# Optimization experiments

Measured on AMD Instinct MI355X. Metric: run time of the kernel, lower is better.

The kernel has to match this reference:

```python
"""Bidirectional hybrid encoder block: parallel short gated convolution and multi-head latent attention.

One pre-norm residual layer followed by a final RMSNorm.
  h  = RMSNorm(x)
  z  = h @ W_in        single combined projection whose columns are split into
                       [conv B | conv C | conv h | q_a | kv_a | k_rope | gate_A | gate_B]
  A  = B * conv3_centred(C * h_conv)                         (short gated conv, 2048 ch)
  Bm = MLA(q_a, kv_a, k_rope)  (low-rank q / kv, decoupled rotary key, no mask)
  y_n = branch_n @ W_branch[n]                               (each branch -> D_MODEL)
  m  = sigmoid(gate_A) * y_A + sigmoid(gate_B) * y_B         (per-channel gates)
  x  = x + m @ W_out
  x  = x + SwiGLU(RMSNorm(x))
  out = RMSNorm(x)
Inputs : x (BATCH, SEQ, D_MODEL) f32, positions (BATCH, SEQ) int32, per-layer weights
         stacked along a leading DEPTH axis.
Output : (BATCH, SEQ, D_MODEL)
"""
import math
import jax, jax.numpy as jnp
from jax import lax

D_MODEL = 4096
BATCH = 4
SEQ = 4096
DEPTH = 1

CONV_DIM = D_MODEL // 2
CONV_WIDTH = 3
N_HEADS = 16
QK_NOPE_DIM = 128
QK_ROPE_DIM = 64
V_HEAD_DIM = 128
QK_HEAD_DIM = QK_NOPE_DIM + QK_ROPE_DIM
Q_LORA_RANK = 1024
KV_LORA_RANK = 512
N_BRANCHES = 2
D_FF = ((8 * D_MODEL // 3 + 255) // 256) * 256
ROPE_THETA = 10000.0
RMS_EPS = 1e-6
Q_BLOCK = 128
SOFTMAX_SCALE = 1.0 / math.sqrt(QK_HEAD_DIM)

IN_SPLITS = (CONV_DIM, CONV_DIM, CONV_DIM, Q_LORA_RANK, KV_LORA_RANK, QK_ROPE_DIM,
             N_BRANCHES * D_MODEL)
IN_COLS = CONV_DIM * 3 + Q_LORA_RANK + KV_LORA_RANK + QK_ROPE_DIM + N_BRANCHES * D_MODEL


def split_columns(z, widths):
    parts = []
    start = 0
    for wdt in widths:
        parts.append(z[..., start:start + wdt])
        start += wdt
    return parts


def rms_norm(x, g):
    xf = x.astype(jnp.float32)
    inv = lax.rsqrt(jnp.mean(xf * xf, axis=-1, keepdims=True) + RMS_EPS)
    return (xf * inv * g.astype(jnp.float32)).astype(x.dtype)


def centred_short_conv(u, w):
    up = jnp.pad(u, ((0, 0), (1, 1), (0, 0)))
    return up[:, :-2] * w[0] + up[:, 1:-1] * w[1] + up[:, 2:] * w[2]


def rotary(t, cos, sin):
    half = t.shape[-1] // 2
    t1, t2 = t[..., :half], t[..., half:]
    return jnp.concatenate([t1 * cos - t2 * sin, t1 * sin + t2 * cos], axis=-1)


def mla_attention(q_nope, q_rope, k_nope, k_rope, v):
    b, s, h, _ = q_nope.shape
    nblk = s // Q_BLOCK

    def to_blocks(t):
        return jnp.swapaxes(t.reshape((b, nblk, Q_BLOCK) + t.shape[2:]), 0, 1)

    def block(qs):
        qn, qr = qs
        sc = jnp.einsum('bqhd,bkhd->bhqk', qn, k_nope).astype(jnp.float32)
        sc = sc + jnp.einsum('bqhr,bkr->bhqk', qr, k_rope).astype(jnp.float32)
        p = jax.nn.softmax(sc * SOFTMAX_SCALE, axis=-1).astype(v.dtype)
        return jnp.einsum('bhqk,bkhd->bqhd', p, v)

    out = lax.map(block, (to_blocks(q_nope), to_blocks(q_rope)))
    return jnp.swapaxes(out, 0, 1).reshape(b, s, h * V_HEAD_DIM)


def setup_inputs(seed: int = 0) -> dict:
    key = jax.random.key(seed)
    ks = jax.random.split(key, 20)

    def w(k, shape, fan_in):
        return jax.random.normal(k, shape, jnp.float32) * (fan_in ** -0.5)

    def gain(k, shape):
        return 1.0 + 0.02 * jax.random.normal(k, shape, jnp.float32)

    x = jax.random.normal(ks[0], (BATCH, SEQ, D_MODEL), jnp.float32)
    positions = (jnp.arange(SEQ, dtype=jnp.int32)[None, :]
                 + jax.random.randint(ks[1], (BATCH, 1), 0, 1024, dtype=jnp.int32))
    return {
        "x": x,
        "positions": positions,
        "g_mix": gain(ks[2], (DEPTH, D_MODEL)),
        "w_in": w(ks[3], (DEPTH, D_MODEL, IN_COLS), D_MODEL),
        "b_gate": 0.01 * jax.random.normal(ks[4], (DEPTH, N_BRANCHES * D_MODEL), jnp.float32),
        "conv_w": w(ks[5], (DEPTH, CONV_WIDTH, CONV_DIM), CONV_WIDTH),
        "g_q_a": gain(ks[6], (DEPTH, Q_LORA_RANK)),
        "w_q_b": w(ks[7], (DEPTH, Q_LORA_RANK, N_HEADS * QK_HEAD_DIM), Q_LORA_RANK),
        "g_kv_a": gain(ks[8], (DEPTH, KV_LORA_RANK)),
        "w_kv_b": w(ks[9], (DEPTH, KV_LORA_RANK, N_HEADS * (QK_NOPE_DIM + V_HEAD_DIM)), KV_LORA_RANK),
        "w_branch": w(ks[10], (DEPTH, N_BRANCHES, CONV_DIM, D_MODEL), CONV_DIM),
        "w_out": w(ks[11], (DEPTH, D_MODEL, D_MODEL), D_MODEL),
        "g_ffn": gain(ks[12], (DEPTH, D_MODEL)),
        "w_ffn_gate": w(ks[13], (DEPTH, D_MODEL, D_FF), D_MODEL),
        "w_ffn_up": w(ks[14], (DEPTH, D_MODEL, D_FF), D_MODEL),
        "w_ffn_down": w(ks[15], (DEPTH, D_FF, D_MODEL), D_FF),
        "g_final": gain(ks[16], (D_MODEL,)),
    }


def reference(x, positions, g_mix, w_in, b_gate, conv_w, g_q_a, w_q_b, g_kv_a, w_kv_b,
              w_branch, w_out, g_ffn, w_ffn_gate, w_ffn_up, w_ffn_down, g_final):
    b, s, d = x.shape
    dt = x.dtype
    inv_freq = ROPE_THETA ** (-jnp.arange(0, QK_ROPE_DIM, 2, dtype=jnp.float32) / QK_ROPE_DIM)
    ang = positions.astype(jnp.float32)[..., None] * inv_freq[None, None, :]
    cos, sin = jnp.cos(ang).astype(dt), jnp.sin(ang).astype(dt)

    for l in range(DEPTH):
        h = rms_norm(x, g_mix[l])
        z = h @ w_in[l]
        c_b, c_c, c_h, q_a, kv_a, k_rope, z_gate = split_columns(z, IN_SPLITS)

        y_a = c_b * centred_short_conv(c_c * c_h, conv_w[l])

        q = (rms_norm(q_a, g_q_a[l]) @ w_q_b[l]).reshape(b, s, N_HEADS, QK_HEAD_DIM)
        q_nope, q_rope = q[..., :QK_NOPE_DIM], q[..., QK_NOPE_DIM:]
        q_rope = rotary(q_rope, cos[:, :, None, :], sin[:, :, None, :])
        kv = (rms_norm(kv_a, g_kv_a[l]) @ w_kv_b[l]).reshape(b, s, N_HEADS, QK_NOPE_DIM + V_HEAD_DIM)
        k_nope, v = kv[..., :QK_NOPE_DIM], kv[..., QK_NOPE_DIM:]
        k_rope = rotary(k_rope, cos, sin)
        y_b = mla_attention(q_nope, q_rope, k_nope, k_rope, v)

        y_br = jnp.einsum('nbsc,ncd->bsnd', jnp.stack([y_a, y_b], axis=0), w_branch[l])
        gates = jax.nn.sigmoid((z_gate + b_gate[l]).astype(jnp.float32)).astype(dt)
        merged = jnp.sum(gates.reshape(b, s, N_BRANCHES, d) * y_br, axis=2)
        x = x + merged @ w_out[l]

        h2 = rms_norm(x, g_ffn[l])
        x = x + (jax.nn.silu(h2 @ w_ffn_gate[l]) * (h2 @ w_ffn_up[l])) @ w_ffn_down[l]

    return rms_norm(x, g_final)
```

## Files before the change

### kernel.hip

```cpp
#include <hip/hip_runtime.h>
#include <hip/hip_bf16.h>
#include <cstdio>
#include <cstdint>

#ifndef PROBE_DUP
#define PROBE_DUP -1
#endif
#define DUP(k) (PROBE_DUP == (k) ? 2 : 1)
#ifndef MK_PER_PHASE
#define MK_PER_PHASE 0
#endif

namespace pg8 {
#define PG8_LAS __attribute__((address_space(3)))
typedef unsigned short bf16_t;
typedef short bf16x8 __attribute__((ext_vector_type(8)));
typedef float f32x4 __attribute__((ext_vector_type(4)));
typedef float f32x2 __attribute__((ext_vector_type(2)));
typedef unsigned u32x4 __attribute__((ext_vector_type(4)));
constexpr int BM = 256, BK = 64, HALF = 128, HTB = HALF * BK * 2, STAGE_BYTES = 8 * HTB, NXCD = 8, WGM = 8;

__host__ __device__ __forceinline__ int lds_byte(int r, int c) { const int st = (r >> 4) * 2 + (c >> 5), rr = r & 15, cc = c & 31, ob = rr * 64 + cc * 2; return st * 1024 + (ob ^ (((ob >> 9) & 1) << 5)); }
__host__ __device__ __forceinline__ void stage_rc(int b, int& R, int& C) { const int st = b / 1024, sb = b % 1024, swz = sb ^ (((sb >> 9) & 1) << 5); R = (st >> 1) * 16 + swz / 64; C = (st & 1) * 32 + (swz % 64) / 2; }
__host__ __device__ __forceinline__ int perm32(int rho) { const int n = rho >> 4, i = rho & 15; return 8 * (i >> 2) + 4 * n + (i & 3); }

struct Unit { int pm, pn; };
struct Gemm { const bf16_t* A; const bf16_t* Bt; int M, N, K, lda, ldb; };

struct StaticOrder {
    int nM, nN, nwg, G, c, wgm;
    __host__ __device__ void init(int M, int N, int G_, int c_, int wgm_ = WGM) { nM = M / BM; nN = N / BM; nwg = nM * nN; G = G_; c = c_; wgm = wgm_; }
    __host__ __device__ bool next(int i, Unit& u) const {
        const long L = (long)i * G + c; if (L >= nwg) return false;
        int wgid = (int)L; { const int q = nwg / NXCD, r = nwg % NXCD, xcd = wgid % NXCD, off = wgid / NXCD; wgid = (xcd < r ? xcd * (q + 1) : r * (q + 1) + (xcd - r) * q) + off; }
        const int nig = wgm * nN, gid = wgid / nig, fm = gid * wgm, gsz = (nM - fm) < wgm ? (nM - fm) : wgm;
        u.pm = fm + ((wgid % nig) % gsz); u.pn = (wgid % nig) / gsz; return true;
    }
    __device__ __forceinline__ void a_ready(const Unit&) const {}
    __device__ __forceinline__ void done(const Unit&) const {}
};

__device__ __forceinline__ unsigned cvt_pk_bf16(float lo, float hi) { unsigned r; asm volatile("v_cvt_pk_bf16_f32 %0, %1, %2" : "=v"(r) : "v"(lo), "v"(hi)); return r; }
__device__ __forceinline__ unsigned pk4_fp8(float a, float b, float c, float d) { int w = __builtin_amdgcn_cvt_pk_fp8_f32(a, b, 0, false); w = __builtin_amdgcn_cvt_pk_fp8_f32(c, d, w, true); return (unsigned)w; }
typedef unsigned u32x2 __attribute__((ext_vector_type(2)));
__device__ __forceinline__ float bf_lo(unsigned w) { return __uint_as_float(w << 16); }
__device__ __forceinline__ float bf_hi(unsigned w) { return __uint_as_float(w & 0xffff0000u); }
__device__ __forceinline__ float sigmoidf_fast(float v) { return __builtin_amdgcn_rcpf(1.0f + __expf(-v)); }

typedef f32x4 Acc[2][2][4][2];

__device__ __forceinline__ void store_tile_bf16(const Acc& acc, bf16_t* base, int ldc, int row0, int col0, float sc = 1.0f) {
#pragma unroll
    for (int ai = 0; ai < 2; ++ai)
#pragma unroll
        for (int m = 0; m < 4; ++m) { bf16_t* rowp = base + (size_t)(row0 + ai * HALF + m * 16) * ldc + col0;
#pragma unroll
            for (int bj = 0; bj < 2; ++bj) { const f32x4 v0 = acc[ai][bj][m][0] * sc, v1 = acc[ai][bj][m][1] * sc;
                u32x4 w; w.x = cvt_pk_bf16(v0[0], v0[1]); w.y = cvt_pk_bf16(v0[2], v0[3]); w.z = cvt_pk_bf16(v1[0], v1[1]); w.w = cvt_pk_bf16(v1[2], v1[3]);
                *(u32x4*)(rowp + bj * HALF) = w; } }
}

struct EpiZ {
    static constexpr bool PERM = true, HAS_MID = false; static constexpr int NST = 16;
    bf16_t *zc, *zs, *zg, *zr;
    __device__ __forceinline__ void operator()(const Acc& acc, const Unit& u, int wr, int wc, int fr, int fq) const {
        const int pn = u.pn; bf16_t* base; int ldc, colt;
        if (pn < 24) { base = zc; ldc = 6144; colt = pn * 256; }
        else if (pn < 30) { base = zs; ldc = 1536; colt = (pn - 24) * 256; }
        else { base = zr; ldc = 256; colt = 0; }
        store_tile_bf16(acc, base, ldc, u.pm * BM + wr * 64 + fr, colt + wc * 32 + 8 * fq);
    }
};
struct EpiG8 {
    static constexpr bool PERM = true, HAS_MID = false; static constexpr int NST = 16;
    unsigned char* zg; float sc;
    __device__ __forceinline__ void operator()(const Acc& acc, const Unit& u, int, int, int, int) const {
        int tz = threadIdx.x; asm volatile("" : "+v"(tz));
        const int wid_ = tz >> 6, lane_ = tz & 63, wr = wid_ >> 2, wc = wid_ & 3, fr = lane_ & 15, fq = lane_ >> 4;
        unsigned char* zb = zg + (size_t)(u.pm * BM + wr * 64 + fr) * 8192 + u.pn * 256 + wc * 32 + 8 * fq;
#pragma unroll
        for (int ai = 0; ai < 2; ++ai)
#pragma unroll
            for (int m = 0; m < 4; ++m)
#pragma unroll
                for (int bj = 0; bj < 2; ++bj) { const f32x4 v0 = acc[ai][bj][m][0] * sc, v1 = acc[ai][bj][m][1] * sc;
                    u32x2 w; w.x = pk4_fp8(v0[0], v0[1], v0[2], v0[3]); w.y = pk4_fp8(v1[0], v1[1], v1[2], v1[3]);
                    *(u32x2*)(zb + (size_t)(ai * HALF + m * 16) * 8192 + bj * HALF) = w; }
    }
};
struct EpiZ8 {
    static constexpr bool PERM = true, HAS_MID = false; static constexpr int NST = 16;
    bf16_t *zg, *zs, *zr; float sc;
    __device__ __forceinline__ void operator()(const Acc& acc, const Unit& u, int, int, int, int) const {
        int tz = threadIdx.x; asm volatile("" : "+v"(tz));
        const int wid_ = tz >> 6, lane_ = tz & 63, wr = wid_ >> 2, wc = wid_ & 3, fr = lane_ & 15, fq = lane_ >> 4;
        const int pn = u.pn; bf16_t* base; int ldc, colt;
        if (pn < 6) { base = zs; ldc = 1536; colt = pn * 256; }
        else { base = zr; ldc = 256; colt = 0; }
        store_tile_bf16(acc, base, ldc, u.pm * BM + wr * 64 + fr, colt + wc * 32 + 8 * fq, sc);
    }
};
struct EpiBf16 {
    static constexpr bool PERM = true, HAS_MID = false; static constexpr int NST = 16;
    bf16_t* O; int ldc; float sc;
    __device__ __forceinline__ void operator()(const Acc& acc, const Unit& u, int wr, int wc, int fr, int fq) const {
        store_tile_bf16(acc, O, ldc, u.pm * BM + wr * 64 + fr, u.pn * BM + wc * 32 + 8 * fq, sc);
    }
};
struct EpiQ {
    static constexpr bool PERM = true, HAS_MID = false; static constexpr int NST = 16;
    unsigned char* Q8; const float* cs; float sc;
    __device__ __forceinline__ void operator()(const Acc& acc, const Unit& u, int wr, int wc, int fr, int fq) const {
        const int row0 = u.pm * BM + wr * 64 + fr;
        if (u.pn < 8) {
#pragma unroll
            for (int ai = 0; ai < 2; ++ai)
#pragma unroll
                for (int m = 0; m < 4; ++m) { unsigned char* rowp = Q8 + (size_t)(row0 + ai * HALF + m * 16) * 3072 + wc * 32 + 8 * fq;
#pragma unroll
                    for (int bj = 0; bj < 2; ++bj) { const f32x4 v0 = acc[ai][bj][m][0] * sc, v1 = acc[ai][bj][m][1] * sc;
                        u32x2 w; w.x = pk4_fp8(v0[0], v0[1], v0[2], v0[3]); w.y = pk4_fp8(v1[0], v1[1], v1[2], v1[3]);
                        *(u32x2*)(rowp + (2 * u.pn + bj) * 192) = w; } }
            return; }
        const int head = 4 * (u.pn - 8) + wc, i0 = 8 * fq;
#pragma unroll
        for (int ai = 0; ai < 2; ++ai)
#pragma unroll
            for (int m = 0; m < 4; ++m) { const int row = row0 + ai * HALF + m * 16;
                const f32x4* cp = (const f32x4*)(cs + (size_t)row * 64 + i0 * 2);
                const f32x4 c01 = cp[0], c23 = cp[1], c45 = cp[2], c67 = cp[3];
                const f32x4 a0 = acc[ai][0][m][0] * sc, a1 = acc[ai][0][m][1] * sc, b0 = acc[ai][1][m][0] * sc, b1 = acc[ai][1][m][1] * sc;
                float o1[8], o2[8];
                o1[0] = a0[0] * c01[0] - b0[0] * c01[1]; o2[0] = a0[0] * c01[1] + b0[0] * c01[0];
                o1[1] = a0[1] * c01[2] - b0[1] * c01[3]; o2[1] = a0[1] * c01[3] + b0[1] * c01[2];
                o1[2] = a0[2] * c23[0] - b0[2] * c23[1]; o2[2] = a0[2] * c23[1] + b0[2] * c23[0];
                o1[3] = a0[3] * c23[2] - b0[3] * c23[3]; o2[3] = a0[3] * c23[3] + b0[3] * c23[2];
                o1[4] = a1[0] * c45[0] - b1[0] * c45[1]; o2[4] = a1[0] * c45[1] + b1[0] * c45[0];
                o1[5] = a1[1] * c45[2] - b1[1] * c45[3]; o2[5] = a1[1] * c45[3] + b1[1] * c45[2];
                o1[6] = a1[2] * c67[0] - b1[2] * c67[1]; o2[6] = a1[2] * c67[1] + b1[2] * c67[0];
                o1[7] = a1[3] * c67[2] - b1[3] * c67[3]; o2[7] = a1[3] * c67[3] + b1[3] * c67[2];
                u32x2 w1, w2;
                w1.x = pk4_fp8(o1[0], o1[1], o1[2], o1[3]); w1.y = pk4_fp8(o1[4], o1[5], o1[6], o1[7]);
                w2.x = pk4_fp8(o2[0], o2[1], o2[2], o2[3]); w2.y = pk4_fp8(o2[4], o2[5], o2[6], o2[7]);
                unsigned char* rowp = Q8 + (size_t)row * 3072 + head * 192 + 128 + i0;
                *(u32x2*)rowp = w1; *(u32x2*)(rowp + 32) = w2; }
    }
};
struct EpiKV {
    static constexpr bool PERM = true, HAS_MID = false; static constexpr int NST = 16;
    unsigned char* K8n; unsigned char* V8T; float sc;
    __device__ __forceinline__ void operator()(const Acc& acc, const Unit& u, int wr, int wc, int fr, int fq) const {
        const int row0 = u.pm * BM + wr * 64 + fr, c0 = wc * 32 + 8 * fq;
        const int q = fr & 3; const unsigned sel = (unsigned)q | ((unsigned)(4 + q) << 8) | 0x0c0c0000u;
        unsigned char* vt = V8T + ((size_t)(((u.pm >> 4) * 16 + u.pn) * 64 + (u.pm & 15) * 4 + wr) * 128 + c0 + q) * 64 + 4 * (fr >> 2);
#pragma unroll
        for (int ai = 0; ai < 2; ++ai)
#pragma unroll
            for (int m = 0; m < 4; ++m) { const size_t row = (size_t)(row0 + ai * HALF + m * 16);
                { const f32x4 v0 = acc[ai][0][m][0] * sc, v1 = acc[ai][0][m][1] * sc; u32x2 w; w.x = pk4_fp8(v0[0], v0[1], v0[2], v0[3]); w.y = pk4_fp8(v1[0], v1[1], v1[2], v1[3]);
                  *(u32x2*)(K8n + row * 2048 + u.pn * 128 + c0) = w; }
#pragma unroll
                for (int n = 0; n < 2; ++n) { const f32x4 v = acc[ai][1][m][n] * sc; const int W = (int)pk4_fp8(v[0], v[1], v[2], v[3]);
                    const unsigned x0 = (unsigned)__builtin_amdgcn_update_dpp(0, W, 0x00, 0xF, 0xF, true), x1 = (unsigned)__builtin_amdgcn_update_dpp(0, W, 0x55, 0xF, 0xF, true);
                    const unsigned x2 = (unsigned)__builtin_amdgcn_update_dpp(0, W, 0xAA, 0xF, 0xF, true), x3 = (unsigned)__builtin_amdgcn_update_dpp(0, W, 0xFF, 0xF, 0xF, true);
                    const unsigned t01 = __builtin_amdgcn_perm(x1, x0, sel), t23 = __builtin_amdgcn_perm(x3, x2, sel);
                    *(unsigned*)(vt + (size_t)(ai * 2) * (128 * 64) + (4 * n) * 64 + 16 * m) = __builtin_amdgcn_perm(t23, t01, 0x05040100u); } }
    }
};
struct EpiGate {
    static constexpr bool PERM = true, HAS_MID = true; static constexpr int NST = 8;
    static constexpr int KSW = 32;
    static constexpr float SB = 2048.0f;
    const unsigned char* zg; const float* bg; bf16_t* O;
#define F8(w, i) __builtin_amdgcn_cvt_f32_fp8((int)(w), i)
    __device__ __forceinline__ static float pre(float z, float b) { return fminf(fmaxf(z + b, -40.f), 40.f); }
    __device__ __forceinline__ static float ratio(float za, float ba, float zb, float bb) { return SB * (1.0f + __expf(-pre(zb, bb))) * __builtin_amdgcn_rcpf(1.0f + __expf(-pre(za, ba))); }
    __device__ __forceinline__ static float sg(float z, float b) { return (1.0f / SB) * __builtin_amdgcn_rcpf(1.0f + __expf(-pre(z, b))); }
    __device__ __forceinline__ void mid(Acc& acc, const Unit& u, int, int, int, int) const {
        int tz = threadIdx.x; asm volatile("" : "+v"(tz));
        const int wid_ = tz >> 6, lane_ = tz & 63, wr = wid_ >> 2, wc = wid_ & 3, fr = lane_ & 15, fq = lane_ >> 4;
        const int row0 = u.pm * BM + wr * 64 + fr, col0 = u.pn * BM + wc * 32 + 8 * fq;
#pragma unroll
        for (int bj = 0; bj < 2; ++bj) { const int col = col0 + bj * HALF;
            const f32x4 bA0 = *(const f32x4*)(bg + col), bA1 = *(const f32x4*)(bg + col + 4), bB0 = *(const f32x4*)(bg + 4096 + col), bB1 = *(const f32x4*)(bg + 4096 + col + 4);
#pragma unroll
            for (int ai = 0; ai < 2; ++ai) { u32x2 ga[4], gb[4];
#pragma unroll
                for (int m = 0; m < 4; ++m) { const unsigned char* rp = zg + (size_t)(row0 + ai * HALF + m * 16) * 8192 + col; ga[m] = *(const u32x2*)rp; gb[m] = *(const u32x2*)(rp + 4096); }
                asm volatile("s_waitcnt vmcnt(0)" ::: "memory");
#pragma unroll
                for (int m = 0; m < 4; ++m) { const u32x2 a = ga[m], b = gb[m]; f32x4 r0, r1;
                    r0[0] = ratio(F8(a.x, 0), bA0[0], F8(b.x, 0), bB0[0]); r0[1] = ratio(F8(a.x, 1), bA0[1], F8(b.x, 1), bB0[1]);
                    r0[2] = ratio(F8(a.x, 2), bA0[2], F8(b.x, 2), bB0[2]); r0[3] = ratio(F8(a.x, 3), bA0[3], F8(b.x, 3), bB0[3]);
                    r1[0] = ratio(F8(a.y, 0), bA1[0], F8(b.y, 0), bB1[0]); r1[1] = ratio(F8(a.y, 1), bA1[1], F8(b.y, 1), bB1[1]);
                    r1[2] = ratio(F8(a.y, 2), bA1[2], F8(b.y, 2), bB1[2]); r1[3] = ratio(F8(a.y, 3), bA1[3], F8(b.y, 3), bB1[3]);
                    acc[ai][bj][m][0] *= r0; acc[ai][bj][m][1] *= r1; }
                asm volatile("" ::: "memory"); }
            asm volatile("" ::: "memory"); }
    }
    __device__ __forceinline__ void operator()(const Acc& acc, const Unit& u, int wr, int wc, int fr, int fq) const {
        const int row0 = u.pm * BM + wr * 64 + fr, col0 = u.pn * BM + wc * 32 + 8 * fq;
#pragma unroll
        for (int bj = 0; bj < 2; ++bj) { const int col = col0 + bj * HALF;
            u32x2 gb[2][4];
#pragma unroll
            for (int ai = 0; ai < 2; ++ai)
#pragma unroll
                for (int m = 0; m < 4; ++m) gb[ai][m] = *(const u32x2*)(zg + (size_t)(row0 + ai * HALF + m * 16) * 8192 + 4096 + col);
            const f32x4 bB0 = *(const f32x4*)(bg + 4096 + col), bB1 = *(const f32x4*)(bg + 4096 + col + 4);
            asm volatile("s_waitcnt vmcnt(0)" ::: "memory");
#pragma unroll
            for (int ai = 0; ai < 2; ++ai)
#pragma unroll
                for (int m = 0; m < 4; ++m) { const size_t row = (size_t)(row0 + ai * HALF + m * 16); const u32x2 b = gb[ai][m];
                    const f32x4 v0 = acc[ai][bj][m][0], v1 = acc[ai][bj][m][1];
                    u32x4 w;
                    w.x = cvt_pk_bf16(v0[0] * sg(F8(b.x, 0), bB0[0]), v0[1] * sg(F8(b.x, 1), bB0[1]));
                    w.y = cvt_pk_bf16(v0[2] * sg(F8(b.x, 2), bB0[2]), v0[3] * sg(F8(b.x, 3), bB0[3]));
                    w.z = cvt_pk_bf16(v1[0] * sg(F8(b.y, 0), bB1[0]), v1[1] * sg(F8(b.y, 1), bB1[1]));
                    w.w = cvt_pk_bf16(v1[2] * sg(F8(b.y, 2), bB1[2]), v1[3] * sg(F8(b.y, 3), bB1[3]));
                    *(u32x4*)(O + row * 4096 + col) = w; } }
    }
};
struct EpiResF32 {
    static constexpr bool PERM = false, HAS_MID = false; static constexpr int NST = 8;
    const float* base; float* out; int ldc;
    __device__ __forceinline__ void operator()(const Acc& acc, const Unit& u, int wr, int wc, int fr, int fq) const {
        const int row0 = u.pm * BM + wr * 64 + fr, col0 = u.pn * BM + wc * 32 + 4 * fq;
#pragma unroll
        for (int ai = 0; ai < 2; ++ai) { f32x4 b[4][2][2];
#pragma unroll
            for (int m = 0; m < 4; ++m) { const size_t off = (size_t)(row0 + ai * HALF + m * 16) * ldc + col0;
#pragma unroll
                for (int bj = 0; bj < 2; ++bj)
#pragma unroll
                    for (int n = 0; n < 2; ++n) b[m][bj][n] = *(const f32x4*)(base + off + bj * HALF + n * 16); }
            asm volatile("" ::: "memory");
#pragma unroll
            for (int m = 0; m < 4; ++m) { const size_t off = (size_t)(row0 + ai * HALF + m * 16) * ldc + col0;
#pragma unroll
                for (int bj = 0; bj < 2; ++bj)
#pragma unroll
                    for (int n = 0; n < 2; ++n) *(f32x4*)(out + off + bj * HALF + n * 16) = b[m][bj][n] + acc[ai][bj][m][n]; }
            asm volatile("" ::: "memory"); }
    }
};
struct EpiRes1 {
    static constexpr bool PERM = true, HAS_MID = false; static constexpr int NST = 8;
    const float* base; bf16_t* xb; float* slots; int ldc;
    __device__ __forceinline__ void operator()(const Acc& acc, const Unit& u, int wr, int wc, int fr, int fq) const {
        const int row0 = u.pm * BM + wr * 64 + fr, col0 = u.pn * BM + wc * 32 + 8 * fq;
#pragma unroll
        for (int ai = 0; ai < 2; ++ai) { f32x4 b[4][2][2];
#pragma unroll
            for (int m = 0; m < 4; ++m) { const size_t off = (size_t)(row0 + ai * HALF + m * 16) * ldc + col0;
#pragma unroll
                for (int bj = 0; bj < 2; ++bj)
#pragma unroll
                    for (int n = 0; n < 2; ++n) b[m][bj][n] = *(const f32x4*)(base + off + bj * HALF + n * 4); }
            asm volatile("" ::: "memory");
#pragma unroll
            for (int m = 0; m < 4; ++m) { const int row = row0 + ai * HALF + m * 16; const size_t off = (size_t)row * ldc + col0; float ss = 0.f;
#pragma unroll
                for (int bj = 0; bj < 2; ++bj) { const f32x4 v0 = b[m][bj][0] + acc[ai][bj][m][0], v1 = b[m][bj][1] + acc[ai][bj][m][1];
                    ss += ((v0[0] * v0[0] + v0[1] * v0[1]) + (v0[2] * v0[2] + v0[3] * v0[3])) + ((v1[0] * v1[0] + v1[1] * v1[1]) + (v1[2] * v1[2] + v1[3] * v1[3]));
                    u32x4 w; w.x = cvt_pk_bf16(v0[0], v0[1]); w.y = cvt_pk_bf16(v0[2], v0[3]); w.z = cvt_pk_bf16(v1[0], v1[1]); w.w = cvt_pk_bf16(v1[2], v1[3]);
                    *(u32x4*)(xb + off + bj * HALF) = w; }
                ss += __shfl_xor(ss, 16); ss += __shfl_xor(ss, 32);
                if (fq == 0) slots[(size_t)row * 64 + 4 * u.pn + wc] = ss; }
            asm volatile("" ::: "memory"); }
    }
};
struct EpiResB {
    static constexpr bool PERM = true, HAS_MID = false; static constexpr int NST = 16;
    bf16_t* xb; int ldc;
    __device__ __forceinline__ void operator()(const Acc& acc, const Unit& u, int wr, int wc, int fr, int fq) const {
        const int row0 = u.pm * BM + wr * 64 + fr, col0 = u.pn * BM + wc * 32 + 8 * fq;
        u32x4 b[2][4][2];
#pragma unroll
        for (int ai = 0; ai < 2; ++ai)
#pragma unroll
            for (int m = 0; m < 4; ++m)
#pragma unroll
                for (int bj = 0; bj < 2; ++bj) b[ai][m][bj] = *(const u32x4*)(xb + (size_t)(row0 + ai * HALF + m * 16) * ldc + col0 + bj * HALF);
        asm volatile("" ::: "memory");
#pragma unroll
        for (int ai = 0; ai < 2; ++ai)
#pragma unroll
            for (int m = 0; m < 4; ++m)
#pragma unroll
                for (int bj = 0; bj < 2; ++bj) { const u32x4 x = b[ai][m][bj]; const f32x4 v0 = acc[ai][bj][m][0], v1 = acc[ai][bj][m][1];
                    u32x4 w; w.x = cvt_pk_bf16(bf_lo(x.x) + v0[0], bf_hi(x.x) + v0[1]); w.y = cvt_pk_bf16(bf_lo(x.y) + v0[2], bf_hi(x.y) + v0[3]);
                    w.z = cvt_pk_bf16(bf_lo(x.z) + v1[0], bf_hi(x.z) + v1[1]); w.w = cvt_pk_bf16(bf_lo(x.w) + v1[2], bf_hi(x.w) + v1[3]);
                    *(u32x4*)(xb + (size_t)(row0 + ai * HALF + m * 16) * ldc + col0 + bj * HALF) = w; }
    }
};
struct EpiSwiGLU {
    static constexpr bool PERM = true, HAS_MID = false; static constexpr int NST = 8;
    bf16_t* O; int ldc; const float* inv;
    __device__ __forceinline__ static float sw(float g, float u) { return g * __builtin_amdgcn_rcpf(1.0f + __expf(-g)) * u; }
    __device__ __forceinline__ void operator()(const Acc& acc, const Unit& u, int wr, int wc, int fr, int fq) const {
        const int row0 = u.pm * BM + wr * 64 + fr, col0 = u.pn * HALF + wc * 32 + 8 * fq;
        float ivs[2][4];
#pragma unroll
        for (int ai = 0; ai < 2; ++ai)
#pragma unroll
            for (int m = 0; m < 4; ++m) ivs[ai][m] = inv[row0 + ai * HALF + m * 16];
        asm volatile("s_waitcnt vmcnt(0)" ::: "memory");
#pragma unroll
        for (int ai = 0; ai < 2; ++ai)
#pragma unroll
            for (int m = 0; m < 4; ++m) { const float iv = ivs[ai][m];
                const f32x4 g0 = acc[ai][0][m][0] * iv, g1 = acc[ai][0][m][1] * iv, u0 = acc[ai][1][m][0] * iv, u1 = acc[ai][1][m][1] * iv;
                u32x4 w;
                w.x = cvt_pk_bf16(sw(g0[0], u0[0]), sw(g0[1], u0[1])); w.y = cvt_pk_bf16(sw(g0[2], u0[2]), sw(g0[3], u0[3]));
                w.z = cvt_pk_bf16(sw(g1[0], u1[0]), sw(g1[1], u1[1])); w.w = cvt_pk_bf16(sw(g1[2], u1[2]), sw(g1[3], u1[3]));
                *(u32x4*)(O + (size_t)(row0 + ai * HALF + m * 16) * ldc + col0) = w; }
    }
};

template <class Epi, class Sched, bool ALIGN_EPI = false, bool SP2 = false, bool RELAX = true, bool FP8 = false, bool MIXED = false, bool SC = false>
__device__ __forceinline__ void gemm_phase(PG8_LAS unsigned char* lds, const Gemm g, const Sched& S, const Epi& E) {
    int tid_ = threadIdx.x; asm volatile("" : "+v"(tid_));
    const int tid = tid_, wid = __builtin_amdgcn_readfirstlane(tid >> 6), lane = tid & 63, wr = wid >> 2, wc = wid & 3, fr = lane & 15, fq = lane >> 4;
    const int K = g.K, nt = K / BK; int tmid = nt / 2; if constexpr (MIXED) tmid = Epi::KSW;
    unsigned voffA, voffB;
    { int R, C; stage_rc(tid * 16, R, C); const int Rb = Epi::PERM ? ((R & ~31) + perm32(R & 31)) : R;
      voffA = (unsigned)(R * g.lda + C) * 2u; voffB = (unsigned)(Rb * g.ldb + C) * 2u; }
    const size_t d64A = (size_t)64 * g.lda * 2, d64B = (size_t)64 * g.ldb * 2;
    const size_t kstep = (size_t)(BK * 2);
    const size_t hsA = (size_t)HALF * g.lda * 2, hsB = (size_t)HALF * g.ldb * 2;
    const size_t tsA = 2 * hsA, tsB = 2 * hsB;
    const unsigned ldsw = (unsigned)wid * 1024u;
    const int aoff = lds_byte(wr * 64 + fr, fq * 8), boff = lds_byte(wc * 32 + fr, fq * 8);
#define PG8_SA(b, h) (((b) * 2 + (h)) * HTB)
#define PG8_SB(b, h) ((4 + (b) * 2 + (h)) * HTB)
#define PG8_STAGE(bufoff, gbase, X) do { _Pragma("unroll") for (int _i = 0; _i < 2; ++_i) \
        __builtin_amdgcn_global_load_lds((const unsigned*)((const char*)(gbase) + _i * d64##X + voff##X), (PG8_LAS unsigned*)(lds + (bufoff) + ldsw + _i * 8192), 16, 0, 0); } while (0)
#define PG8_LDA(dst, b, h) do { _Pragma("unroll") for (int m = 0; m < 4; ++m) _Pragma("unroll") for (int k = 0; k < 2; ++k) dst[m][k] = *(const PG8_LAS bf16x8*)(lds + PG8_SA(b, h) + aoff + m * 2048 + k * 1024); } while (0)
#define PG8_LDB(dst, b, h) do { _Pragma("unroll") for (int n = 0; n < 2; ++n) _Pragma("unroll") for (int k = 0; k < 2; ++k) dst[n][k] = *(const PG8_LAS bf16x8*)(lds + PG8_SB(b, h) + boff + n * 2048 + k * 1024); } while (0)
    typedef long l64x2 __attribute__((ext_vector_type(2)));
    typedef int i32x4 __attribute__((ext_vector_type(4))); typedef int i32x8 __attribute__((ext_vector_type(8)));
#define PG8_MMA(ai, bj, At, Bt, F8) do { __builtin_amdgcn_s_setprio(1); \
        if constexpr (!(F8)) { _Pragma("unroll") for (int k = 0; k < 2; ++k) _Pragma("unroll") for (int m = 0; m < 4; ++m) _Pragma("unroll") for (int n = 0; n < 2; ++n) \
            acc[ai][bj][m][n] = __builtin_amdgcn_mfma_f32_16x16x32_bf16(Bt[n][k], At[m][k], acc[ai][bj][m][n], 0, 0, 0); } \
        else if constexpr (!SC) { _Pragma("unroll") for (int k = 0; k < 2; ++k) _Pragma("unroll") for (int hh = 0; hh < 2; ++hh) _Pragma("unroll") for (int m = 0; m < 4; ++m) _Pragma("unroll") for (int n = 0; n < 2; ++n) \
            acc[ai][bj][m][n] = __builtin_amdgcn_mfma_f32_16x16x32_fp8_fp8(__builtin_bit_cast(l64x2, Bt[n][k])[hh], __builtin_bit_cast(l64x2, At[m][k])[hh], acc[ai][bj][m][n], 0, 0, 0); } \
        else { _Pragma("unroll") for (int m = 0; m < 4; ++m) _Pragma("unroll") for (int n = 0; n < 2; ++n) { \
            const i32x8 b8_ = __builtin_shufflevector(__builtin_bit_cast(i32x4, Bt[n][0]), __builtin_bit_cast(i32x4, Bt[n][1]), 0, 1, 2, 3, 4, 5, 6, 7); \
            const i32x8 a8_ = __builtin_shufflevector(__builtin_bit_cast(i32x4, At[m][0]), __builtin_bit_cast(i32x4, At[m][1]), 0, 1, 2, 3, 4, 5, 6, 7); \
            acc[ai][bj][m][n] = __builtin_amdgcn_mfma_scale_f32_16x16x128_f8f6f4(b8_, a8_, acc[ai][bj][m][n], 0, 0, 0, 0, 0, 0); } } \
        __builtin_amdgcn_s_setprio(0); } while (0)
#define PG8_WAIT_V(n) asm volatile("s_waitcnt vmcnt(" #n ")" ::: "memory")
#define PG8_WAIT_L(n) asm volatile("s_waitcnt lgkmcnt(" #n ")" ::: "memory")
#define PG8_BAR __builtin_amdgcn_s_barrier()
#define PG8_SCHED __builtin_amdgcn_sched_barrier(0)
    Unit cur, nxt; int ui = 0;
    if (!S.next(0, cur)) return;
    Acc acc;
#pragma unroll
    for (int a = 0; a < 2; ++a)
#pragma unroll
        for (int b = 0; b < 2; ++b)
#pragma unroll
            for (int m = 0; m < 4; ++m)
#pragma unroll
                for (int n = 0; n < 2; ++n) acc[a][b][m][n] = (f32x4){0.f, 0.f, 0.f, 0.f};
    bf16x8 At[4][2], B0[2][2], B1[2][2];
    const char* cA = (const char*)g.A + (size_t)cur.pm * tsA; const char* cB = (const char*)g.Bt + (size_t)cur.pn * tsB;
    S.a_ready(cur);
    if constexpr (SP2) {
        PG8_STAGE(PG8_SB(0, 0), cB, B); PG8_STAGE(PG8_SB(0, 1), cB + hsB, B); PG8_STAGE(PG8_SA(0, 0), cA, A); PG8_STAGE(PG8_SA(0, 1), cA + hsA, A);
        if (wr == 1) PG8_BAR;
        PG8_WAIT_V(2); PG8_BAR;
        PG8_STAGE(PG8_SB(1, 0), cB + kstep, B); PG8_STAGE(PG8_SA(1, 0), cA + kstep, A); PG8_STAGE(PG8_SB(1, 1), cB + hsB + kstep, B);
        PG8_WAIT_V(0); PG8_BAR;
    } else {
        PG8_STAGE(PG8_SB(0, 0), cB, B); PG8_STAGE(PG8_SA(0, 0), cA, A); PG8_STAGE(PG8_SB(0, 1), cB + hsB, B); PG8_STAGE(PG8_SA(0, 1), cA + hsA, A);
        if (wr == 1) PG8_BAR;
        PG8_WAIT_V(4); PG8_BAR;
        PG8_STAGE(PG8_SB(1, 0), cB + kstep, B); PG8_STAGE(PG8_SA(1, 0), cA + kstep, A); PG8_STAGE(PG8_SB(1, 1), cB + hsB + kstep, B);
        PG8_WAIT_V(6); PG8_BAR;
    }
    for (;;) {
        const bool has_next = S.next(ui + 1, nxt);
        const char* nA = has_next ? (const char*)g.A + (size_t)nxt.pm * tsA : cA; const char* nB = has_next ? (const char*)g.Bt + (size_t)nxt.pn * tsB : cB;
        static_assert(SP2, "only the two-blocks-per-barrier K-loop is kept");
#define PG8_TRIP(T, WV, F8) do { const int t = (T); const bool last = (t == nt - 2); \
            const char* a1 = cA + (size_t)(t + 1) * kstep; \
            const char* a2 = last ? nA : cA + (size_t)(t + 2) * kstep; const char* b2 = last ? nB : cB + (size_t)(t + 2) * kstep; \
            const char* a3 = a2 + kstep; const char* b3 = b2 + kstep; \
            if (last && has_next) S.a_ready(nxt); \
            if constexpr (Epi::HAS_MID) { if (t == tmid) E.mid(acc, cur, wr, wc, fr, fq); } \
            PG8_LDB(B0, 0, 0); PG8_LDB(B1, 0, 1); PG8_SCHED; PG8_LDA(At, 0, 0); PG8_STAGE(PG8_SA(1, 1), a1 + hsA, A); \
            asm volatile("s_waitcnt vmcnt(%0)" :: "n"(WV) : "memory"); PG8_WAIT_L(0); PG8_BAR; PG8_MMA(0, 0, At, B0, F8); PG8_MMA(0, 1, At, B1, F8); PG8_BAR; PG8_SCHED; \
            PG8_LDA(At, 0, 1); PG8_STAGE(PG8_SB(0, 0), b2, B); PG8_STAGE(PG8_SB(0, 1), b2 + hsB, B); PG8_STAGE(PG8_SA(0, 0), a2, A); \
            asm volatile("s_waitcnt vmcnt(%0)" :: "n"(WV) : "memory"); PG8_WAIT_L(0); PG8_BAR; PG8_MMA(1, 0, At, B0, F8); PG8_MMA(1, 1, At, B1, F8); PG8_BAR; PG8_SCHED; \
            PG8_LDB(B0, 1, 0); PG8_LDB(B1, 1, 1); PG8_SCHED; PG8_LDA(At, 1, 0); PG8_STAGE(PG8_SA(0, 1), a2 + hsA, A); \
            PG8_WAIT_V(8); PG8_WAIT_L(0); PG8_BAR; PG8_MMA(0, 0, At, B0, F8); PG8_MMA(0, 1, At, B1, F8); PG8_BAR; PG8_SCHED; \
            PG8_LDA(At, 1, 1); PG8_STAGE(PG8_SB(1, 0), b3, B); PG8_STAGE(PG8_SB(1, 1), b3 + hsB, B); PG8_STAGE(PG8_SA(1, 0), a3, A); \
            PG8_WAIT_V(8); PG8_WAIT_L(0); PG8_BAR; PG8_MMA(1, 0, At, B0, F8); PG8_MMA(1, 1, At, B1, F8); PG8_BAR; PG8_SCHED; } while (0)
        if constexpr (MIXED) { static_assert(!RELAX && !FP8, "mixed K-loop: plain waits"); for (int tt = 0; tt < Epi::KSW; tt += 2) PG8_TRIP(tt, 8, false); for (int tt = Epi::KSW; tt < nt; tt += 2) PG8_TRIP(tt, 8, true); }
        else if constexpr (RELAX) { PG8_TRIP(0, 8 + Epi::NST, FP8); for (int tt = 2; tt < nt; tt += 2) PG8_TRIP(tt, 8, FP8); }
        else { for (int tt = 0; tt < nt; tt += 2) PG8_TRIP(tt, 8, FP8); }
#undef PG8_TRIP
        if constexpr (ALIGN_EPI) { if (wr == 0) PG8_BAR; }
        E(acc, cur, wr, wc, fr, fq); S.done(cur);
        if (!has_next) break;
#pragma unroll
        for (int a = 0; a < 2; ++a)
#pragma unroll
            for (int b = 0; b < 2; ++b)
#pragma unroll
                for (int m = 0; m < 4; ++m)
#pragma unroll
                    for (int n = 0; n < 2; ++n) acc[a][b][m][n] = (f32x4){0.f, 0.f, 0.f, 0.f};
        cur = nxt; cA = nA; cB = nB; ++ui;
        if constexpr (ALIGN_EPI) { if (wr == 1) PG8_BAR; }
    }
    PG8_WAIT_V(0);
    if constexpr (!ALIGN_EPI) { if (wr == 0) PG8_BAR; }
    PG8_BAR;
#undef PG8_SA
#undef PG8_SB
#undef PG8_STAGE
#undef PG8_LDA
#undef PG8_LDB
#undef PG8_MMA
#undef PG8_WAIT_V
#undef PG8_WAIT_L
#undef PG8_BAR
#undef PG8_SCHED
}
}

namespace mla {
using bf16x8 = __attribute__((ext_vector_type(8))) short;
using s16x4  = __attribute__((ext_vector_type(4))) short;
using f32x16 = __attribute__((ext_vector_type(16))) float;
using u32x4  = __attribute__((ext_vector_type(4))) unsigned;
typedef unsigned short bf16_t;
using u32x2 = __attribute__((ext_vector_type(2))) unsigned;
constexpr int NW = 8, QBLK = 32, KVBLK = 64;
constexpr float SCALE = 0.07216878364870323f;
constexpr float THR = 4.f;
constexpr float PLOG2 = 3.f;
constexpr int SDEPTH = 1;
constexpr int KROW = 200;
constexpr int VROW = 72;
constexpr int SHM_V = 128 * VROW, SHM_K = KVBLK * KROW, NVB = 3, SHM_ATTN = NVB * SHM_V + 2 * SHM_K + NW * 64 * 4;
static_assert(SHM_ATTN <= 131072, "attention LDS fits the ring region");
constexpr int LDQ8 = 3072, LDK8 = 2048, LDKR8 = 64, LDKV = 4096, LDO = 8192;
constexpr float OSC = 64.0f;
#define MLA_KSWZ(row, colB) ((row) * 384 + ((colB) ^ ((((row) >> 1) & 7) << 4)))
#define MLA_SBAR() __builtin_amdgcn_sched_barrier(0)
#define MLA_SBM() __builtin_amdgcn_sched_barrier(0x406)
__device__ __forceinline__ int crow(int r, int hi) { return (r & 3) + 8 * (r >> 2) + 4 * hi; }
__device__ __forceinline__ unsigned cvtpk(float lo, float hi) { unsigned r; asm volatile("v_cvt_pk_bf16_f32 %0, %1, %2" : "=v"(r) : "v"(lo), "v"(hi)); return r; }
__device__ __forceinline__ bf16x8 ld8(const bf16_t* p) { return *reinterpret_cast<const bf16x8*>(p); }

constexpr float THR_L2 = THR * 1.4426950408889634f;
template <bool FIRST> __device__ __forceinline__ void partialSM(f32x16& p0, f32x16& p1, f32x16& mneg, float& alpha) {
  float pmax = p0[0];
#pragma unroll
  for (int r = 1; r < 16; ++r) pmax = fmaxf(pmax, p0[r]);
#pragma unroll
  for (int r = 0; r < 16; ++r) pmax = fmaxf(pmax, p1[r]);
  { auto rr = __builtin_amdgcn_permlane32_swap(__float_as_uint(pmax), __float_as_uint(pmax), false, false);
    pmax = fmaxf(__uint_as_float(rr[0]), __uint_as_float(rr[1])); }
  float delta = pmax - PLOG2;
  if (!FIRST && __builtin_expect(__all(delta <= THR_L2), 1)) { alpha = 1.f; }
  else { if (!FIRST) delta = fmaxf(delta, 0.f);
    alpha = __builtin_amdgcn_exp2f(-delta);
#pragma unroll
    for (int r = 0; r < 16; ++r) { p0[r] -= delta; p1[r] -= delta; mneg[r] -= delta; } }
#pragma unroll
  for (int r = 0; r < 16; ++r) p0[r] = __builtin_amdgcn_exp2f(p0[r]);
}
__device__ __forceinline__ void finishSM(f32x16& p0, f32x16& p1, float alpha, float& l_reg, long& pa0, long& pa1, long& pa2, long& pa3) {
#pragma unroll
  for (int r = 0; r < 16; ++r) p1[r] = __builtin_amdgcn_exp2f(p1[r]);
  float ps = 0;
#pragma unroll
  for (int r = 0; r < 16; ++r) ps += p0[r];
#pragma unroll
  for (int r = 0; r < 16; ++r) ps += p1[r];
  { auto rr = __builtin_amdgcn_permlane32_swap(__float_as_uint(ps), __float_as_uint(ps), false, false);
    ps = __uint_as_float(rr[0]) + __uint_as_float(rr[1]); }
  l_reg = l_reg * alpha + ps;
#define MLA_PK4(P, BASE, OUT) do { const unsigned a_ = pg8::pk4_fp8(P[BASE + 0], P[BASE + 1], P[BASE + 2], P[BASE + 3]), b_ = pg8::pk4_fp8(P[BASE + 4], P[BASE + 5], P[BASE + 6], P[BASE + 7]); \
    auto r_ = __builtin_amdgcn_permlane32_swap(a_, b_, false, false); OUT = (long)(((unsigned long long)r_[1] << 32) | (unsigned long long)r_[0]); } while (0)
  MLA_PK4(p0, 0, pa0); MLA_PK4(p0, 8, pa1); MLA_PK4(p1, 0, pa2); MLA_PK4(p1, 8, pa3);
#undef MLA_PK4
}
#define MLA_LDV(addr) (*reinterpret_cast<const volatile __attribute__((address_space(3))) long*>((uintptr_t)(unsigned)(addr)))
typedef long l64x4 __attribute__((ext_vector_type(4))); typedef int i32x8 __attribute__((ext_vector_type(8)));
#define MLA_MMA64(a4, b4, c) __builtin_amdgcn_mfma_scale_f32_32x32x64_f8f6f4(__builtin_bit_cast(i32x8, a4), __builtin_bit_cast(i32x8, b4), c, 0, 0, 0, 0, 0, 0)
struct VFrag { l64x4 v; };
template <int D0> __device__ __forceinline__ void pv_read(VFrag& f, int vb) {
  f.v[0] = MLA_LDV(vb + D0 * 32 * VROW); f.v[1] = MLA_LDV(vb + D0 * 32 * VROW + 16); f.v[2] = MLA_LDV(vb + D0 * 32 * VROW + 32); f.v[3] = MLA_LDV(vb + D0 * 32 * VROW + 48);
}
#define MLA_KLD(T, s_, rb) do { T[0] = MLA_LDV(kb + BUFOFF + (rb) * 32 * KROW + (4 * (s_)) * 16); T[1] = MLA_LDV(kb + BUFOFF + (rb) * 32 * KROW + (4 * (s_) + 1) * 16); \
    T[2] = MLA_LDV(kb + BUFOFF + (rb) * 32 * KROW + (4 * (s_) + 2) * 16); T[3] = MLA_LDV(kb + BUFOFF + (rb) * 32 * KROW + (4 * (s_) + 3) * 16); } while (0)
template <int BUFOFF, bool PFV> __device__ __forceinline__ void qkt(f32x16& p0, f32x16& p1, const f32x16& mneg, int kb, const l64x4* qv, VFrag& fa, VFrag& fb, int vb) {
  l64x4 t0, t1, t2;
  MLA_KLD(t0, 0, 0); MLA_KLD(t1, 0, 1); MLA_KLD(t2, 1, 0);
  p0 = MLA_MMA64(t0, qv[0], mneg); MLA_SBM(); MLA_KLD(t0, 1, 1);
  p1 = MLA_MMA64(t1, qv[0], mneg); MLA_SBM(); MLA_KLD(t1, 2, 0);
  p0 = MLA_MMA64(t2, qv[1], p0); MLA_SBM(); MLA_KLD(t2, 2, 1);
  p1 = MLA_MMA64(t0, qv[1], p1); MLA_SBM(); if constexpr (PFV) pv_read<0>(fa, vb);
  p0 = MLA_MMA64(t1, qv[2], p0); MLA_SBM(); if constexpr (PFV) pv_read<1>(fb, vb);
  p1 = MLA_MMA64(t2, qv[2], p1); MLA_SBM();
}
#undef MLA_KLD
__device__ __forceinline__ void pv_mma(f32x16& od, const VFrag& f, long pa0, long pa1, long pa2, long pa3) {
  const l64x4 pa = {pa0, pa1, pa2, pa3};
  od = MLA_MMA64(pa, f.v, od);
}
__device__ __forceinline__ void pv_d0_pre(f32x16* o, int vb, long pa0, long pa1, long pa2, long pa3, VFrag& fa, VFrag& fb) {
  pv_mma(o[0], fa, pa0, pa1, pa2, pa3); MLA_SBM();
  pv_read<2>(fa, vb);
  pv_mma(o[1], fb, pa0, pa1, pa2, pa3); MLA_SBM();
  pv_read<3>(fb, vb);
  pv_mma(o[2], fa, pa0, pa1, pa2, pa3); MLA_SBM();
  pv_mma(o[3], fb, pa0, pa1, pa2, pa3);
}
__device__ __forceinline__ void pv_d0(f32x16* o, int vb, long pa0, long pa1, long pa2, long pa3) {
  VFrag fa, fb;
  pv_read<0>(fa, vb); pv_read<1>(fb, vb);
  pv_d0_pre(o, vb, pa0, pa1, pa2, pa3, fa, fb);
}
#define MLA_PIN2(a, b) asm volatile("" : "+v"(a), "+v"(b))

__device__ __forceinline__ void attn_unit(const unsigned char* __restrict__ Q8, const unsigned char* __restrict__ K8, const unsigned char* __restrict__ Kr8,
                                          const unsigned char* __restrict__ Vh, unsigned char* __restrict__ Ob, int seq, char* lds) {
  const int tid = threadIdx.x, wid = tid >> 6, lane = tid & 63, r32 = lane & 31, hi = lane >> 5;
  char* V_lds = lds; char* K_lds = lds + NVB * SHM_V;
  float* ws = (float*)(lds + NVB * SHM_V + 2 * SHM_K) + wid * 64; float* li_l = ws; float* al_l = ws + 32;
  float l_reg = 0; f32x16 o[4] = {}; l64x4 qv[3]; f32x16 mneg;
#pragma unroll
  for (int r = 0; r < 16; ++r) mneg[r] = PLOG2;
  { int tq = threadIdx.x; asm volatile("" : "+v"(tq));
    const unsigned qoff = (unsigned)((tq >> 6) * QBLK + (tq & 31)) * (unsigned)LDQ8 + (unsigned)(((tq >> 5) & 1) * 8);
    const unsigned char* qp = Q8 + qoff;
#pragma unroll
    for (int d0 = 0; d0 < 12; ++d0) qv[d0 >> 2][d0 & 3] = *(const long*)(qp + d0 * 16); }
  const int vst = (tid >> 2) * VROW + (tid & 3) * 16;
  const int kr = tid >> 3, kc = tid & 7;
  const int kst = kr * KROW + kc * 16, rst = kr * KROW + 128 + kc * 8;
  const int vb0 = (int)(uintptr_t)V_lds + r32 * VROW + hi * 8;
  const int kb = (int)(uintptr_t)K_lds + r32 * KROW + hi * 8;
  struct { u32x4 vs; u32x4 kn; long krp; } sr_[SDEPTH];
  const unsigned offV = (unsigned)tid * 16u, offK = (unsigned)(kr * LDK8 + kc * 16), offR = (unsigned)(kr * LDKR8 + kc * 8);
#define MLA_SLOAD(i, k0) do { const unsigned char* vb_ = Vh + (size_t)(k0) * 128; const unsigned char* kb_ = K8 + (size_t)(k0) * LDK8; const unsigned char* rb_ = Kr8 + (size_t)(k0) * LDKR8; \
    sr_[i].vs = *(const u32x4*)(vb_ + offV); \
    sr_[i].kn = *(const u32x4*)(kb_ + offK); sr_[i].krp = *(const long*)(rb_ + offR); } while (0)
#define MLA_SWRITE(b, vo, i) do { *(u32x2*)(V_lds + (vo) + vst) = (u32x2){sr_[i].vs.x, sr_[i].vs.y}; *(u32x2*)(V_lds + (vo) + vst + 8) = (u32x2){sr_[i].vs.z, sr_[i].vs.w}; \
    *(u32x2*)(K_lds + (b) * SHM_K + kst) = (u32x2){sr_[i].kn.x, sr_[i].kn.y}; *(u32x2*)(K_lds + (b) * SHM_K + kst + 8) = (u32x2){sr_[i].kn.z, sr_[i].kn.w}; \
    *(long*)(K_lds + (b) * SHM_K + rst) = sr_[i].krp; } while (0)
#define MLA_SWAIT() do { if constexpr (SDEPTH == 2) asm volatile("s_waitcnt vmcnt(4)" ::: "memory"); else asm volatile("s_waitcnt vmcnt(0)" ::: "memory"); } while (0)
#define MLA_RESC(a) do { if (__any((a) < 1.f)) { if (hi == 0) al_l[r32] = (a); asm volatile("s_waitcnt lgkmcnt(0)" ::: "memory"); \
    _Pragma("unroll") for (int d = 0; d < 4; ++d) _Pragma("unroll") for (int r = 0; r < 16; ++r) o[d][r] *= al_l[crow(r, hi)]; } } while (0)
  f32x16 pA0, pA1, pB0, pB1; float alA, alB; long pa0, pa1, pa2, pa3; const int NT = seq / KVBLK;
  constexpr int SE = 0, SO = SDEPTH - 1;
  static_assert(SDEPTH == 1, "one tile of register staging");
#define MLA_VNEXT(v) ((v) + SHM_V == NVB * SHM_V ? 0 : (v) + SHM_V)
  MLA_SLOAD(SE, 0); asm volatile("s_waitcnt vmcnt(0)" ::: "memory"); MLA_SWRITE(0, 0, SE); __syncthreads();
  mla::VFrag fa, fb;
  qkt<0, false>(pA0, pA1, mneg, kb, qv, fa, fb, vb0); partialSM<true>(pA0, pA1, mneg, alA);
  MLA_SLOAD(SO, KVBLK);
  MLA_SWAIT(); MLA_SWRITE(1, SHM_V, SO); __syncthreads();
  int vo = 0;
  for (int j = 1; j + 1 < NT; j += 2) {
    { const int vw = MLA_VNEXT(MLA_VNEXT(vo));
      MLA_SBAR(); qkt<SHM_K, true>(pB0, pB1, mneg, kb, qv, fa, fb, vb0 + vo);
      finishSM(pA0, pA1, alA, l_reg, pa0, pa1, pa2, pa3); MLA_SBAR();
      MLA_SLOAD(SO, (j + 1) * KVBLK); MLA_SBAR();
      pv_d0_pre(o, vb0 + vo, pa0, pa1, pa2, pa3, fa, fb); partialSM<false>(pB0, pB1, mneg, alB); MLA_PIN2(pB0, pB1);
      MLA_SWAIT(); MLA_SWRITE(0, vw, SE);
      MLA_RESC(alB); __syncthreads(); vo = MLA_VNEXT(vo); }
    { const int vw = MLA_VNEXT(MLA_VNEXT(vo));
      MLA_SBAR(); qkt<0, true>(pA0, pA1, mneg, kb, qv, fa, fb, vb0 + vo);
      finishSM(pB0, pB1, alB, l_reg, pa0, pa1, pa2, pa3); MLA_SBAR();
      MLA_SLOAD(SE, (j + 2) * KVBLK); MLA_SBAR();
      pv_d0_pre(o, vb0 + vo, pa0, pa1, pa2, pa3, fa, fb); partialSM<false>(pA0, pA1, mneg, alA); MLA_PIN2(pA0, pA1);
      MLA_SWAIT(); MLA_SWRITE(1, vw, SO);
      MLA_RESC(alA); __syncthreads(); vo = MLA_VNEXT(vo); }
  }
  MLA_SBAR(); qkt<SHM_K, true>(pB0, pB1, mneg, kb, qv, fa, fb, vb0 + vo);
  finishSM(pA0, pA1, alA, l_reg, pa0, pa1, pa2, pa3); MLA_SBAR();
  pv_d0_pre(o, vb0 + vo, pa0, pa1, pa2, pa3, fa, fb); partialSM<false>(pB0, pB1, mneg, alB);
  MLA_RESC(alB);
  finishSM(pB0, pB1, alB, l_reg, pa0, pa1, pa2, pa3); MLA_SBAR();
  pv_d0(o, vb0 + MLA_VNEXT(vo), pa0, pa1, pa2, pa3);
#undef MLA_VNEXT
  if (hi == 0) li_l[r32] = l_reg; asm volatile("s_waitcnt lgkmcnt(0)" ::: "memory");
  { int tz = threadIdx.x; asm volatile("" : "+v"(tz));
    const int lane2 = tz & 63, r32b = lane2 & 31, hib = lane2 >> 5, widb = tz >> 6;
    unsigned char* Ow = Ob + (long)(widb * QBLK) * LDO + r32b;
#pragma unroll
    for (int r = 0; r < 16; ++r) { const int orow = crow(r, hib); const float rl = OSC * __builtin_amdgcn_rcpf(li_l[orow]);
#pragma unroll
      for (int d0 = 0; d0 < 4; ++d0) Ow[(long)orow * LDO + d0 * 32] = (unsigned char)(__builtin_amdgcn_cvt_pk_fp8_f32(o[d0][r] * rl, 0.f, 0, false) & 0xff); } }
#undef MLA_SLOAD
#undef MLA_SWRITE
#undef MLA_SWAIT
#undef MLA_RESC
}
}

constexpr int NWAVES = 8;
constexpr int BATCH = 4, SEQ = 4096, DM = 4096, M = BATCH * SEQ;
constexpr int CONV = 2048, QL = 1024, KVL = 512, NH = 16, DFF = 11008;
constexpr int IN_COLS = 15936, NZ = 16128;
constexpr int NQ = 3072, NKV = 4096, NGU = 2 * DFF;
constexpr float RMS_EPS = 1e-6f;

constexpr size_t MiB = 1u << 20;
constexpr size_t WS_CTL = 0, CTL_ZERO_BYTES = 1 * MiB;
constexpr size_t WS_WIN = 1 * MiB;
constexpr size_t WS_WQB = WS_WIN + (size_t)NZ * DM * 2;
constexpr size_t WS_WKVB = WS_WQB + (size_t)NQ * QL * 2;
constexpr size_t WS_WBR = WS_WKVB + (size_t)NKV * KVL * 2;
constexpr size_t WS_WOUT = WS_WBR + (size_t)DM * DM * 2;
constexpr size_t WS_WGU = WS_WOUT + (size_t)DM * DM * 2;
constexpr size_t WS_WDN = WS_WGU + (size_t)NGU * DM * 2;
constexpr size_t WS_RA = WS_WDN + (size_t)DM * DFF * 2;
constexpr size_t WS_ZC = WS_RA + (size_t)M * DM * 2;
constexpr size_t WS_ZS = WS_ZC + (size_t)M * 6144 * 2;
constexpr size_t WS_ZR = WS_ZS + (size_t)M * 1536 * 2;
constexpr size_t WS_ZG = WS_ZR + (size_t)M * 256 * 2;
constexpr size_t WS_H8 = WS_ZG + (size_t)M * 8192 * 2;
constexpr size_t WS_END = WS_H8 + (size_t)M * DM;
constexpr size_t WS_WG8 = WS_WIN;
constexpr size_t WS_KV = WS_ZC, WS_H2 = WS_ZC, WS_ACT = WS_ZC + (size_t)M * DM * 2;
static_assert(WS_ACT + (size_t)M * DFF * 2 <= WS_END, "act overlay fits");
constexpr size_t WS_SLOTS = WS_WIN + 64 * MiB, WS_INV = WS_SLOTS + (size_t)16384 * 64 * 4;
constexpr size_t WS_QN = WS_WIN, WS_KVN = WS_QN + (size_t)M * QL * 2, WS_KR = WS_KVN + (size_t)M * KVL * 2, WS_CS = WS_KR + (size_t)M * 64 * 2;
static_assert(WS_CS + (size_t)M * 64 * 4 <= WS_SLOTS && WS_INV + (size_t)16384 * 4 <= WS_WQB, "P2 / P6 small outputs fit in the dead Win_t region");
constexpr size_t DO_Y = 0, DO_QN = (size_t)M * DM * 2, DO_K8 = DO_QN + (size_t)M * 3072;
static_assert(DO_K8 + (size_t)M * 2048 <= (size_t)M * DM * 4, "d_out scratch fits");
constexpr int CW_TMO = 0, CW_BAR = 4096, CW_RANK = 8192;

constexpr int RING_OFF = 0, RING_BYTES = 131072;
constexpr int LDSCTL_OFF = RING_BYTES, MISC_OFF = LDSCTL_OFF + 320;
constexpr int LDS_BYTES = 147456;

#define GAS __attribute__((address_space(1)))
#define LAS __attribute__((address_space(3)))
typedef unsigned short bf16;
typedef unsigned v4u __attribute__((ext_vector_type(4)));
typedef unsigned v2u __attribute__((ext_vector_type(2)));
typedef float f32x4 __attribute__((ext_vector_type(4)));
typedef GAS unsigned gu32;
#define RLX_AGENT __ATOMIC_RELAXED, __HIP_MEMORY_SCOPE_AGENT
#define LDS_WAIT() asm volatile("s_waitcnt lgkmcnt(0)" ::: "memory")
__device__ __forceinline__ unsigned f2bf(float f) { unsigned u = __builtin_bit_cast(unsigned, f); return (u + 0x7fffu + ((u >> 16) & 1u)) >> 16; }
__device__ __forceinline__ unsigned pk2(float lo, float hi) { return f2bf(lo) | (f2bf(hi) << 16); }
__device__ __forceinline__ float bfl(unsigned w) { return __uint_as_float(w << 16); }
__device__ __forceinline__ float bfh(unsigned w) { return __uint_as_float(w & 0xffff0000u); }

#define XB_TMO      128
#define XB_XCNT(j)  (256  + 64 * (j))
#define XB_XSUB(j)  (1280 + 64 * (j))
#define XB_XGEN(j)  (2304 + 64 * (j))
#define XB_TOP      3328
#define XB_TOPGEN   3392
#define XCD_BAR_WORDS 3456
#define XB_SPIN_CAP (1u << 18)
__device__ __forceinline__ unsigned xb_ld(unsigned* p)              { return __hip_atomic_load(p, __ATOMIC_RELAXED, __HIP_MEMORY_SCOPE_AGENT); }
__device__ __forceinline__ unsigned xb_add(unsigned* p, unsigned v) { return __hip_atomic_fetch_add(p, v, __ATOMIC_RELAXED, __HIP_MEMORY_SCOPE_AGENT); }
__device__ __forceinline__ unsigned xb_xcc_id() { return (unsigned)__builtin_amdgcn_s_getreg((3 << 11) | 20) & 0xFu; }
#define XB_SPIN(cond, bar) do { unsigned _sp = 0; while (cond) { __builtin_amdgcn_s_sleep(1); \
    if ((++_sp & 255u) == 0u) { if (xb_ld(&(bar)[XB_TMO])) break; if (_sp > XB_SPIN_CAP) { atomicAdd(&(bar)[XB_TMO], 1u); break; } } } } while (0)
struct XcdBarrier { unsigned* bar; unsigned x; volatile LAS unsigned* st; };
__device__ __forceinline__ XcdBarrier xcd_barrier_post(unsigned* bar, volatile LAS unsigned* st) {
    XcdBarrier b; b.bar = bar; b.x = xb_xcc_id(); b.st = st;
    if (threadIdx.x == 0) (void)xb_add(&bar[XB_XCNT(b.x)], 1u);
    return b;
}
__device__ __forceinline__ void xcd_barrier_complete(unsigned* bar, unsigned x, unsigned& nloc, unsigned& nx) {
    const unsigned G = gridDim.x * gridDim.y * gridDim.z;
    unsigned sum, cnt, mine, sp = 0u;
    for (;;) {
        sum = 0u; cnt = 0u; mine = 0u;
#pragma unroll
        for (unsigned j = 0; j < 16; ++j) { const unsigned c = xb_ld(&bar[XB_XCNT(j)]); sum += c; cnt += (c > 0u) ? 1u : 0u; mine = (j == x) ? c : mine; }
        if (sum == G) break;
        __builtin_amdgcn_s_sleep(1);
        if ((++sp & 255u) == 0u) { if (xb_ld(&bar[XB_TMO])) break; if (sp > XB_SPIN_CAP) { atomicAdd(&bar[XB_TMO], 1u); break; } }
    }
    nloc = mine > 0u ? mine : 1u; nx = cnt > 0u ? cnt : 1u;
}
__device__ __forceinline__ void xcd_barrier(const XcdBarrier& b) {
    asm volatile("s_waitcnt vmcnt(0)" ::: "memory");
    __syncthreads();
    if (threadIdx.x == 0) {
        unsigned* bar = b.bar;
        __builtin_amdgcn_s_waitcnt(0);
        unsigned nloc = b.st[0], nx = b.st[1];
        if (nloc == 0u) { xcd_barrier_complete(bar, b.x, nloc, nx); b.st[0] = nloc; b.st[1] = nx; }
        const unsigned old = xb_add(&bar[XB_XSUB(b.x)], 1u);
        const unsigned gen = old / nloc;
        if (old + 1u == (gen + 1u) * nloc) {
            __builtin_amdgcn_fence(__ATOMIC_RELEASE, "agent");
            asm volatile("s_waitcnt vmcnt(0)" ::: "memory");
            const unsigned og = xb_add(&bar[XB_TOP], 1u);
            const unsigned tg = og / nx;
            if (og + 1u == (tg + 1u) * nx) xb_add(&bar[XB_TOPGEN], 1u);
            else XB_SPIN(xb_ld(&bar[XB_TOPGEN]) == tg, bar);
            __builtin_amdgcn_fence(__ATOMIC_ACQUIRE, "agent");
            xb_add(&bar[XB_XGEN(b.x)], 1u);
            asm volatile("s_waitcnt vmcnt(0)" ::: "memory");
        } else {
            XB_SPIN(xb_ld(&bar[XB_XGEN(b.x)]) == gen, bar);
            __builtin_amdgcn_fence(__ATOMIC_ACQUIRE, "agent");
            asm volatile("s_waitcnt vmcnt(0)" ::: "memory");
        }
    }
    __syncthreads();
}

__device__ __forceinline__ float wave_sum(float v) {
#pragma unroll
    for (int o = 1; o < 64; o <<= 1) v += __shfl_xor(v, o);
    return v;
}
enum { J_IN = 0, J_QB, J_KVB, J_BR, J_OUT, J_GU, J_DN };
template <int JOB> __device__ __forceinline__ int xmap(int n, int aux) {
    if constexpr (JOB == J_IN) return n;
    else if constexpr (JOB == J_QB) { const int h = n / 192, r = n % 192; return r < 128 ? h * 128 + r : 2048 + (h >> 2) * 256 + ((r - 128) >> 5) * 128 + (h & 3) * 32 + (r & 31); }
    else if constexpr (JOB == J_GU) return (n >> 7) * 256 + aux * 128 + (n & 127);
    else return n;
}
template <int JOB> __device__ __forceinline__ void xpose_tile(const float* W, int Nsrc, int tile, bf16* dst, int ldd, int kofs, int aux, const float* gk, int lane) {
    const int ntn = Nsrc >> 6, k0 = (tile / ntn) << 6, n0 = (tile % ntn) << 6, kb = lane >> 4, nq = lane & 15;
    const GAS f32x4* src = (const GAS f32x4*)(W + (size_t)(k0 + 16 * kb) * Nsrc + n0 + 4 * nq);
    f32x4 v[16];
#pragma unroll
    for (int i = 0; i < 16; ++i) v[i] = src[(size_t)i * (Nsrc >> 2)];
    if (gk) { const GAS f32x4* gp = (const GAS f32x4*)(gk + k0 + 16 * kb);
#pragma unroll
        for (int q = 0; q < 4; ++q) { const f32x4 g4 = gp[q]; v[4 * q] = v[4 * q] * g4.x; v[4 * q + 1] = v[4 * q + 1] * g4.y; v[4 * q + 2] = v[4 * q + 2] * g4.z; v[4 * q + 3] = v[4 * q + 3] * g4.w; } }
    const int nd = xmap<JOB>(n0 + 4 * nq, aux);
    bf16* drow = dst + (size_t)nd * ldd + kofs + k0 + 16 * kb;
#pragma unroll
    for (int j = 0; j < 4; ++j) { v4u a, b;
        a.x = pk2(v[0][j], v[1][j]); a.y = pk2(v[2][j], v[3][j]); a.z = pk2(v[4][j], v[5][j]); a.w = pk2(v[6][j], v[7][j]);
        b.x = pk2(v[8][j], v[9][j]); b.y = pk2(v[10][j], v[11][j]); b.z = pk2(v[12][j], v[13][j]); b.w = pk2(v[14][j], v[15][j]);
        GAS v4u* o = (GAS v4u*)(drow + (size_t)j * ldd); o[0] = a; o[1] = b; }
}
enum { J8_IN = 0, J8_QB, J8_KVB };
template <int JOB8> __device__ __forceinline__ int xmap8(int n) {
    if constexpr (JOB8 == J8_IN) return n >= 7744 ? n - 7744 : 8192 + (n - 6144);
    else if constexpr (JOB8 == J8_QB) return xmap<J_QB>(n, 0);
    else return n;
}
template <int JOB8> __device__ __forceinline__ void xpose_tile_fp8(const float* W, int Nsrc, int k0, int n0, unsigned char* dst, int ldd, float wsc, int lane) {
    const int kb = lane >> 4, nq = lane & 15;
    const GAS f32x4* src = (const GAS f32x4*)(W + (size_t)(k0 + 16 * kb) * Nsrc + n0 + 4 * nq);
    f32x4 v[16];
#pragma unroll
    for (int i = 0; i < 16; ++i) v[i] = src[(size_t)i * (Nsrc >> 2)] * wsc;
    unsigned char* drow = dst + (size_t)xmap8<JOB8>(n0 + 4 * nq) * ldd + k0 + 16 * kb;
#pragma unroll
    for (int j = 0; j < 4; ++j) { v4u a;
        a.x = pg8::pk4_fp8(v[0][j], v[1][j], v[2][j], v[3][j]); a.y = pg8::pk4_fp8(v[4][j], v[5][j], v[6][j], v[7][j]);
        a.z = pg8::pk4_fp8(v[8][j], v[9][j], v[10][j], v[11][j]); a.w = pg8::pk4_fp8(v[12][j], v[13][j], v[14][j], v[15][j]);
        *(GAS v4u*)(drow + (size_t)j * ldd) = a; }
}
template <bool OUTF> __device__ __forceinline__ void rms_row4096(const float* xrow, const float* g, void* orow, int lane) {
    const GAS f32x4* xr = (const GAS f32x4*)xrow + lane;
    f32x4 v[16]; float s = 0.f;
#pragma unroll
    for (int j = 0; j < 16; ++j) { v[j] = xr[64 * j]; s += (v[j].x * v[j].x + v[j].y * v[j].y) + (v[j].z * v[j].z + v[j].w * v[j].w); }
    const float inv = 1.0f / sqrtf(wave_sum(s) * (1.f / 4096.f) + RMS_EPS);
    const GAS f32x4* gr = (const GAS f32x4*)g + lane;
#pragma unroll
    for (int j = 0; j < 16; ++j) { const f32x4 gv = gr[64 * j]; const f32x4 o = v[j] * inv * gv;
        if constexpr (OUTF) ((GAS f32x4*)orow + lane)[64 * j] = o;
        else ((GAS unsigned long long*)orow + lane)[64 * j] = (unsigned long long)pk2(o.x, o.y) | ((unsigned long long)pk2(o.z, o.w) << 32); }
}

struct Args { const float* in[17]; float* out; unsigned char* ws; int ph_lo, ph_hi; };
static_assert(sizeof(Args) == 17 * 8 + 8 + 8 + 8, "no padding in Args");
constexpr int N_PHASES = 11;

__global__ void __launch_bounds__(NWAVES * 64, 2) mega_fwd(Args args) {
    extern __shared__ __attribute__((aligned(16))) unsigned char lds[];
    LAS unsigned char* L = (LAS unsigned char*)lds;
    volatile LAS unsigned* MISC = (volatile LAS unsigned*)(L + MISC_OFF);
    const int tid = threadIdx.x, lane = tid & 63, wave = __builtin_amdgcn_readfirstlane(tid >> 6);
    const int G = gridDim.x; const int bx = blockIdx.x; const int vcu = (G % 8 == 0) ? (bx % 8) * (G / 8) + bx / 8 : bx;
    unsigned char* ws = args.ws;
    gu32* ctl = (gu32*)(ws + WS_CTL);
    const float* x = args.in[0]; const int* positions = (const int*)args.in[1]; const float* g_mix = args.in[2]; const float* w_in = args.in[3];
    const float* b_gate = args.in[4]; const float* conv_w = args.in[5]; const float* g_q_a = args.in[6]; const float* w_q_b = args.in[7];
    const float* g_kv_a = args.in[8]; const float* w_kv_b = args.in[9]; const float* w_branch = args.in[10]; const float* w_out = args.in[11];
    const float* g_ffn = args.in[12]; const float* w_ffn_gate = args.in[13]; const float* w_ffn_up = args.in[14]; const float* w_ffn_down = args.in[15];
    const float* g_final = args.in[16];
    float* out = args.out; unsigned char* ob = (unsigned char*)args.out;
    unsigned char* Wg8_t = ws + WS_WG8; unsigned char* H8 = ws + WS_H8;
    bf16* Win_t = (bf16*)(ws + WS_WIN + 64 * MiB);
    bf16* Wbr_t = (bf16*)(ws + WS_WBR);
    bf16* Wout_t = (bf16*)(ws + WS_WOUT); bf16* Wgu_t = (bf16*)(ws + WS_WGU); bf16* Wdn_t = (bf16*)(ws + WS_WDN);
    bf16* RA = (bf16*)(ws + WS_RA); bf16* zc = (bf16*)(ws + WS_ZC); bf16* zs = (bf16*)(ws + WS_ZS); bf16* zr = (bf16*)(ws + WS_ZR); bf16* zg = (bf16*)(ws + WS_ZG);
    unsigned char* V8T = ws + WS_KV; bf16* H2 = (bf16*)(ws + WS_H2); bf16* ACT = (bf16*)(ws + WS_ACT);
    unsigned char* QN8 = ws + WS_QN; unsigned char* KVN8 = ws + WS_KVN; float* CS = (float*)(ws + WS_CS);
    unsigned char* Wqb8_t = ws + WS_WQB; unsigned char* Wkvb8_t = ws + WS_WKVB;
    float* SLOTS = (float*)(ws + WS_SLOTS); float* INV = (float*)(ws + WS_INV);
    bf16* Y = (bf16*)(ob + DO_Y); unsigned char* Q8 = ob + DO_QN; unsigned char* K8n = ob + DO_K8; unsigned char* KR8 = ws + WS_KR;

    for (int u = tid; u < (LDS_BYTES - LDSCTL_OFF) / 4; u += NWAVES * 64) ((LAS unsigned*)(L + LDSCTL_OFF))[u] = 0u;
    __syncthreads();
    XcdBarrier bar; bar.bar = (unsigned*)(ctl + CW_BAR); bar.x = 0; bar.st = nullptr;
    if (!MK_PER_PHASE) bar = xcd_barrier_post((unsigned*)(ctl + CW_BAR), MISC + 8);
    const int lo = args.ph_lo, hi = args.ph_hi;
#define IN(k) (lo <= (k) && (k) < hi)
#define SEAM(k) do { if (IN(k) && IN((k) + 1)) xcd_barrier(bar); } while (0)
    const int gw = vcu * NWAVES + wave, NGW = G * NWAVES;
    if (!MK_PER_PHASE && tid == 0) { const unsigned xcc_ = xb_xcc_id(); MISC[16] = xcc_; MISC[17] = __hip_atomic_fetch_add((unsigned*)(ctl + CW_RANK + 64 * xcc_), 1u, RLX_AGENT); }

    if (IN(0)) for (int rep_ = 0; rep_ < DUP(0); ++rep_) {
        constexpr int T_IN = (DM / 64) * (IN_COLS / 64), T_BR = (CONV / 64) * (DM / 64), T_G = (DM / 64) * (DFF / 64);
        constexpr int T_QB = (QL / 64) * (NQ / 64), T_KVB = (KVL / 64) * (NKV / 64), T_OUT = (DM / 64) * (DM / 64), T_DN = (DFF / 64) * (DM / 64);
        constexpr int NT0 = T_IN + 2 * T_G + T_QB + T_KVB;
        for (int it = gw; it < NT0; it += NGW) {
            int r = it;
            if (r < T_IN) { const int ntn_ = IN_COLS >> 6, n0_ = (r % ntn_) << 6;
                if (n0_ >= 6144) xpose_tile_fp8<J8_IN>(w_in, IN_COLS, (r / ntn_) << 6, n0_, Wg8_t, DM, 64.0f, lane);
                else xpose_tile<J_IN>(w_in, IN_COLS, r, Win_t, DM, 0, 0, nullptr, lane);
                continue; } r -= T_IN;
            if (r < 2 * T_G) { const int up = r / T_G; r -= up * T_G; xpose_tile<J_GU>(up ? w_ffn_up : w_ffn_gate, DFF, r, Wgu_t, DM, 0, up, g_ffn, lane); continue; } r -= 2 * T_G;
            if (r < T_QB) { const int ntn_ = NQ >> 6; xpose_tile_fp8<J8_QB>(w_q_b, NQ, (r / ntn_) << 6, (r % ntn_) << 6, Wqb8_t, QL, 32.0f, lane); continue; } r -= T_QB;
            { const int ntn_ = NKV >> 6; xpose_tile_fp8<J8_KVB>(w_kv_b, NKV, (r / ntn_) << 6, (r % ntn_) << 6, Wkvb8_t, KVL, 16.0f, lane); }
        }
        for (int rr = gw; rr < 192; rr += NGW) { GAS v4u* p = (GAS v4u*)(Wg8_t + (size_t)(9792 + rr) * DM) + lane;
#pragma unroll
            for (int j = 0; j < 4; ++j) p[64 * j] = (v4u){0u, 0u, 0u, 0u}; }
        for (int m = gw; m < M; m += NGW) {
            const GAS f32x4* xr = (const GAS f32x4*)(x + (size_t)m * DM) + lane; f32x4 v[16]; float s = 0.f;
#pragma unroll
            for (int j = 0; j < 16; ++j) { v[j] = xr[64 * j]; s += (v[j].x * v[j].x + v[j].y * v[j].y) + (v[j].z * v[j].z + v[j].w * v[j].w); }
            const float inv = 1.0f / sqrtf(wave_sum(s) * (1.f / 4096.f) + RMS_EPS);
            const GAS f32x4* gr = (const GAS f32x4*)g_mix + lane;
            GAS unsigned long long* ob_ = (GAS unsigned long long*)(RA + (size_t)m * DM) + lane; GAS unsigned* o8_ = (GAS unsigned*)(H8 + (size_t)m * DM) + lane;
#pragma unroll
            for (int j = 0; j < 16; ++j) { const f32x4 o = v[j] * inv * gr[64 * j];
                ob_[64 * j] = (unsigned long long)pk2(o.x, o.y) | ((unsigned long long)pk2(o.z, o.w) << 32); o8_[64 * j] = pg8::pk4_fp8(o.x, o.y, o.z, o.w); } }
    }
    SEAM(0);
    int cx = bx, vcx = vcu;
    if (!MK_PER_PHASE && lo == 0 && hi > 1) {
        bool uni = (G % 8 == 0);
        for (int j = 0; j < 16; ++j) { const unsigned cnt_ = __hip_atomic_load((unsigned*)(ctl + CW_BAR) + XB_XCNT(j), RLX_AGENT); uni = uni && (j < 8 ? cnt_ == (unsigned)(G / 8) : cnt_ == 0u); }
        if (uni) { const int xcc_ = (int)MISC[16], rk_ = (int)MISC[17]; cx = rk_ * 8 + xcc_; vcx = xcc_ * (G / 8) + rk_; }
    }
    cx = __builtin_amdgcn_readfirstlane(cx); vcx = __builtin_amdgcn_readfirstlane(vcx);

    if (IN(1)) for (int rep_ = 0; rep_ < DUP(1); ++rep_) {
        { pg8::Gemm g{(const bf16*)H8, (const bf16*)Wg8_t, M, 8192, DM / 2, DM / 2, DM / 2}; pg8::StaticOrder S; S.init(M, 8192, G, cx);
          pg8::EpiG8 E{(unsigned char*)zg, 1.0f / 64.0f};
          pg8::gemm_phase<pg8::EpiG8, pg8::StaticOrder, true, true, false, true, false, true>(L + RING_OFF, g, S, E); }
        { pg8::Gemm g{(const bf16*)H8, (const bf16*)(Wg8_t + (size_t)8192 * DM), M, 1792, DM / 2, DM / 2, DM / 2}; pg8::StaticOrder S; S.init(M, 1792, G, cx);
          pg8::EpiZ8 E{zg, zs, zr, 1.0f / 64.0f};
          pg8::gemm_phase<pg8::EpiZ8, pg8::StaticOrder, true, true, false, true, false, true>(L + RING_OFF, g, S, E); }
        { pg8::Gemm g{RA, Win_t, M, 6144, DM, DM, DM}; pg8::StaticOrder S; S.init(M, 6144, G, cx);
          pg8::EpiBf16 E{zc, 6144, 1.0f};
          pg8::gemm_phase<pg8::EpiBf16, pg8::StaticOrder, true, true>(L + RING_OFF, g, S, E); }
        { constexpr int T_BR = (CONV / 64) * (DM / 64), T_OUT = (DM / 64) * (DM / 64); const int rem = ((M / 256) * (1792 / 256)) % G, first = rem, nidle = G - first;
          int tz = threadIdx.x; asm volatile("" : "+v"(tz)); const int lane = tz & 63, wave = __builtin_amdgcn_readfirstlane(tz >> 6);
          if (cx >= first) for (int it = (cx - first) * NWAVES + wave; it < 2 * T_BR + T_OUT; it += nidle * NWAVES) { int r = it;
              if (r < T_BR) { xpose_tile<J_BR>(w_branch, DM, r, Wbr_t, DM, 0, 0, nullptr, lane); continue; } r -= T_BR;
              if (r < T_BR) { xpose_tile_fp8<J8_KVB>(w_branch + (size_t)CONV * DM, DM, (r / (DM >> 6)) << 6, (r % (DM >> 6)) << 6, (unsigned char*)Wbr_t + 4096, DM * 2, 32.0f, lane); continue; } r -= T_BR;
              xpose_tile<J_OUT>(w_out, DM, r, Wout_t, DM, 0, 0, nullptr, lane); } }
    }
    SEAM(1);

    if (IN(2)) for (int rep_ = 0; rep_ < DUP(2); ++rep_) {
        for (int m = gw; m < M; m += NGW) {
            const bf16* zrow = zs + (size_t)m * 1536;
            const v4u q0 = *(const GAS v4u*)(zrow + lane * 8), q1 = *(const GAS v4u*)(zrow + 512 + lane * 8), k0 = *(const GAS v4u*)(zrow + 1024 + lane * 8);
            const unsigned short rraw = zr[(size_t)m * 256 + lane];
            const int pos = positions[m];
            float qa[16], ka[8];
            qa[0] = bfl(q0.x); qa[1] = bfh(q0.x); qa[2] = bfl(q0.y); qa[3] = bfh(q0.y); qa[4] = bfl(q0.z); qa[5] = bfh(q0.z); qa[6] = bfl(q0.w); qa[7] = bfh(q0.w);
            qa[8] = bfl(q1.x); qa[9] = bfh(q1.x); qa[10] = bfl(q1.y); qa[11] = bfh(q1.y); qa[12] = bfl(q1.z); qa[13] = bfh(q1.z); qa[14] = bfl(q1.w); qa[15] = bfh(q1.w);
            ka[0] = bfl(k0.x); ka[1] = bfh(k0.x); ka[2] = bfl(k0.y); ka[3] = bfh(k0.y); ka[4] = bfl(k0.z); ka[5] = bfh(k0.z); ka[6] = bfl(k0.w); ka[7] = bfh(k0.w);
            float sq = 0.f, sk = 0.f;
#pragma unroll
            for (int j = 0; j < 16; ++j) sq += qa[j] * qa[j];
#pragma unroll
            for (int j = 0; j < 8; ++j) sk += ka[j] * ka[j];
            const float iq = 1.0f / sqrtf(wave_sum(sq) * (1.f / 1024.f) + RMS_EPS), ik = 1.0f / sqrtf(wave_sum(sk) * (1.f / 512.f) + RMS_EPS);
            const f32x4 ga0 = *(const GAS f32x4*)(g_q_a + lane * 8), ga1 = *(const GAS f32x4*)(g_q_a + lane * 8 + 4), gb0 = *(const GAS f32x4*)(g_q_a + 512 + lane * 8), gb1 = *(const GAS f32x4*)(g_q_a + 512 + lane * 8 + 4);
            const f32x4 gk0 = *(const GAS f32x4*)(g_kv_a + lane * 8), gk1 = *(const GAS f32x4*)(g_kv_a + lane * 8 + 4);
            v2u o;
            o.x = pg8::pk4_fp8(qa[0] * iq * ga0.x, qa[1] * iq * ga0.y, qa[2] * iq * ga0.z, qa[3] * iq * ga0.w); o.y = pg8::pk4_fp8(qa[4] * iq * ga1.x, qa[5] * iq * ga1.y, qa[6] * iq * ga1.z, qa[7] * iq * ga1.w);
            *(GAS v2u*)(QN8 + (size_t)m * QL + lane * 8) = o;
            o.x = pg8::pk4_fp8(qa[8] * iq * gb0.x, qa[9] * iq * gb0.y, qa[10] * iq * gb0.z, qa[11] * iq * gb0.w); o.y = pg8::pk4_fp8(qa[12] * iq * gb1.x, qa[13] * iq * gb1.y, qa[14] * iq * gb1.z, qa[15] * iq * gb1.w);
            *(GAS v2u*)(QN8 + (size_t)m * QL + 512 + lane * 8) = o;
            o.x = pg8::pk4_fp8(ka[0] * ik * gk0.x, ka[1] * ik * gk0.y, ka[2] * ik * gk0.z, ka[3] * ik * gk0.w); o.y = pg8::pk4_fp8(ka[4] * ik * gk1.x, ka[5] * ik * gk1.y, ka[6] * ik * gk1.z, ka[7] * ik * gk1.w);
            *(GAS v2u*)(KVN8 + (size_t)m * KVL + lane * 8) = o;
            const int i = lane & 31;
            const float invf = powf(10000.0f, -(float)(2 * i) * (1.0f / 64.0f));
            const float ang = (float)pos * invf; float sn, cn; sincosf(ang, &sn, &cn);
            const float mine = __uint_as_float(((unsigned)rraw) << 16), other = __shfl_xor(mine, 32);
            const float rot = lane < 32 ? (mine * cn - other * sn) : (other * sn + mine * cn);
            KR8[(size_t)m * 64 + lane] = (unsigned char)(__builtin_amdgcn_cvt_pk_fp8_f32(rot, 0.f, 0, false) & 0xff);
            if (lane < 32) { float2 c2; c2.x = cn; c2.y = sn; *(float2*)(CS + (size_t)m * 64 + 2 * i) = c2; }
        }
        for (int it = gw; it < (M / 32) * 4; it += NGW) {
            const int r0 = (it >> 2) * 32, c0 = (it & 3) * 512 + lane * 8;
            float w0[8], w1[8], w2[8];
#pragma unroll
            for (int j = 0; j < 8; ++j) { w0[j] = conv_w[c0 + j]; w1[j] = conv_w[CONV + c0 + j]; w2[j] = conv_w[2 * CONV + c0 + j]; }
            float up[8], uc[8], un[8];
#define CONV_U(dst, row) do { const v4u cc = *(const GAS v4u*)(zc + (size_t)(row) * 6144 + 2048 + c0), ch = *(const GAS v4u*)(zc + (size_t)(row) * 6144 + 4096 + c0); \
            dst[0] = bfl(cc.x) * bfl(ch.x); dst[1] = bfh(cc.x) * bfh(ch.x); dst[2] = bfl(cc.y) * bfl(ch.y); dst[3] = bfh(cc.y) * bfh(ch.y); \
            dst[4] = bfl(cc.z) * bfl(ch.z); dst[5] = bfh(cc.z) * bfh(ch.z); dst[6] = bfl(cc.w) * bfl(ch.w); dst[7] = bfh(cc.w) * bfh(ch.w); } while (0)
            if ((r0 & (SEQ - 1)) != 0) CONV_U(up, r0 - 1); else {
#pragma unroll
                for (int j = 0; j < 8; ++j) up[j] = 0.f; }
            CONV_U(uc, r0);
            const bool tail_ok = ((r0 + 32) & (SEQ - 1)) != 0;
#pragma unroll 4
            for (int r = r0; r < r0 + 32; ++r) {
                if (r + 1 < r0 + 32 || tail_ok) CONV_U(un, r + 1); else {
#pragma unroll
                    for (int j = 0; j < 8; ++j) un[j] = 0.f; }
                const v4u cb = *(const GAS v4u*)(zc + (size_t)r * 6144 + c0);
                float yv[8];
#pragma unroll
                for (int j = 0; j < 8; ++j) yv[j] = w0[j] * up[j] + w1[j] * uc[j] + w2[j] * un[j];
                v4u o; o.x = pk2(bfl(cb.x) * yv[0], bfh(cb.x) * yv[1]); o.y = pk2(bfl(cb.y) * yv[2], bfh(cb.y) * yv[3]); o.z = pk2(bfl(cb.z) * yv[4], bfh(cb.z) * yv[5]); o.w = pk2(bfl(cb.w) * yv[6], bfh(cb.w) * yv[7]);
                *(GAS v4u*)(Y + (size_t)r * DM + c0) = o;
#pragma unroll
                for (int j = 0; j < 8; ++j) { up[j] = uc[j]; uc[j] = un[j]; }
            }
#undef CONV_U
        }
    }
    SEAM(2);

    if (IN(3)) for (int rep_ = 0; rep_ < DUP(3); ++rep_) {
        { pg8::Gemm g{(const bf16*)QN8, (const bf16*)Wqb8_t, M, NQ, QL / 2, QL / 2, QL / 2}; pg8::StaticOrder S; S.init(M, NQ, G, cx);
          pg8::EpiQ E{Q8, CS, mla::SCALE * 1.4426950408889634f / 32.0f};
          pg8::gemm_phase<pg8::EpiQ, pg8::StaticOrder, true, true, false, true>(L + RING_OFF, g, S, E); }
        { pg8::Gemm g{(const bf16*)KVN8, (const bf16*)Wkvb8_t, M, NKV, KVL / 2, KVL / 2, KVL / 2}; pg8::StaticOrder S; S.init(M, NKV, G, cx);
          pg8::EpiKV E{K8n, V8T, 1.0f / 16.0f};
          pg8::gemm_phase<pg8::EpiKV, pg8::StaticOrder, true, true, false, true>(L + RING_OFF, g, S, E); }
    }
    SEAM(3);

    if (IN(4)) for (int rep_ = 0; rep_ < DUP(4); ++rep_) {
        for (int i = 0; ; ++i) {
            const int u = i * G + vcx; if (u >= BATCH * NH * (SEQ / 256)) break;
            const int bh = u >> 4, qb = u & 15, b = bh >> 4, h = bh & 15;
            const size_t q0 = (size_t)b * SEQ + (size_t)qb * 256, kbase = (size_t)b * SEQ;
            mla::attn_unit(Q8 + q0 * 3072 + h * 192, K8n + kbase * 2048 + h * 128, KR8 + kbase * 64, V8T + (size_t)bh * (64 * 8192),
                           (unsigned char*)Y + q0 * (DM * 2) + 4096 + h * 128, SEQ, (char*)lds + RING_OFF);
            __syncthreads();
        }
    }
    SEAM(4);

    if (IN(5)) for (int rep_ = 0; rep_ < DUP(5); ++rep_) {
        pg8::Gemm g{Y, Wbr_t, M, DM, 3072, DM, DM}; pg8::StaticOrder S; S.init(M, DM, G, cx);
        pg8::EpiGate E{(const unsigned char*)zg, b_gate, RA};
        pg8::gemm_phase<pg8::EpiGate, pg8::StaticOrder, true, true, false, false, true>(L + RING_OFF, g, S, E);
    }
    SEAM(5);

    if (IN(6)) for (int rep_ = 0; rep_ < DUP(6); ++rep_) {
        pg8::Gemm g{RA, Wout_t, M, DM, DM, DM, DM}; pg8::StaticOrder S; S.init(M, DM, G, cx);
        pg8::EpiRes1 E{x, H2, SLOTS, DM};
        pg8::gemm_phase<pg8::EpiRes1, pg8::StaticOrder, true, true>(L + RING_OFF, g, S, E);
    }
    SEAM(6);

    if (IN(7)) for (int rep_ = 0; rep_ < DUP(7); ++rep_) {
        int tz_ = threadIdx.x; asm volatile("" : "+v"(tz_)); const int lane = tz_ & 63;
        for (int m = gw; m < M; m += NGW) { const float s = wave_sum(SLOTS[(size_t)m * 64 + lane]); if (lane == 0) INV[m] = 1.0f / sqrtf(s * (1.f / 4096.f) + RMS_EPS); }
    }
    SEAM(7);

    if (IN(8)) for (int rep_ = 0; rep_ < DUP(8); ++rep_) {
        pg8::Gemm g{H2, Wgu_t, M, NGU, DM, DM, DM}; pg8::StaticOrder S; S.init(M, NGU, G, cx);
        pg8::EpiSwiGLU E{ACT, DFF, INV};
        pg8::gemm_phase<pg8::EpiSwiGLU, pg8::StaticOrder, true, true>(L + RING_OFF, g, S, E);
        { constexpr int T_DN = (DFF / 64) * (DM / 64); const int rem = S.nwg % G, first = rem, nidle = G - first;
          int tz_ = threadIdx.x; asm volatile("" : "+v"(tz_)); const int lane = tz_ & 63;
          if (cx >= first) for (int it = (cx - first) * NWAVES + wave; it < T_DN; it += nidle * NWAVES) xpose_tile<J_DN>(w_ffn_down, DM, it, Wdn_t, DFF, 0, 0, nullptr, lane); }
    }
    SEAM(8);

    if (IN(9)) for (int rep_ = 0; rep_ < DUP(9); ++rep_) {
        pg8::Gemm g{ACT, Wdn_t, M, DM, DFF, DFF, DFF}; pg8::StaticOrder S; S.init(M, DM, G, cx, 4);
        pg8::EpiResB E{H2, DM};
        pg8::gemm_phase<pg8::EpiResB, pg8::StaticOrder, true, true>(L + RING_OFF, g, S, E);
    }
    SEAM(9);

    if (IN(10)) for (int rep_ = 0; rep_ < DUP(10); ++rep_) {
        int tz_ = threadIdx.x; asm volatile("" : "+v"(tz_)); const int lane = tz_ & 63;
        for (int m = gw; m < M; m += NGW) {
            const GAS v4u* xr = (const GAS v4u*)(H2 + (size_t)m * DM) + lane; v4u v[8]; float s = 0.f;
#pragma unroll
            for (int j = 0; j < 8; ++j) { v[j] = xr[64 * j];
                s += (bfl(v[j].x) * bfl(v[j].x) + bfh(v[j].x) * bfh(v[j].x)) + (bfl(v[j].y) * bfl(v[j].y) + bfh(v[j].y) * bfh(v[j].y))
                   + (bfl(v[j].z) * bfl(v[j].z) + bfh(v[j].z) * bfh(v[j].z)) + (bfl(v[j].w) * bfl(v[j].w) + bfh(v[j].w) * bfh(v[j].w)); }
            const float inv = 1.0f / sqrtf(wave_sum(s) * (1.f / 4096.f) + RMS_EPS);
            const GAS f32x4* gr = (const GAS f32x4*)g_final + 2 * lane; GAS f32x4* orow = (GAS f32x4*)(out + (size_t)m * DM) + 2 * lane;
#pragma unroll
            for (int j = 0; j < 8; ++j) { const f32x4 g0 = gr[128 * j], g1 = gr[128 * j + 1];
                orow[128 * j] = (f32x4){bfl(v[j].x) * inv * g0.x, bfh(v[j].x) * inv * g0.y, bfl(v[j].y) * inv * g0.z, bfh(v[j].y) * inv * g0.w};
                orow[128 * j + 1] = (f32x4){bfl(v[j].z) * inv * g1.x, bfh(v[j].z) * inv * g1.y, bfl(v[j].w) * inv * g1.z, bfh(v[j].w) * inv * g1.w}; }
        }
    }
#undef IN
#undef SEAM
}

extern "C" void kernel_launch(void* const* d_in, const int* in_sizes, int n_in, void* d_out, int out_size, void* d_ws, size_t ws_size, hipStream_t stream) {
    static int grid = 0;
    if (grid == 0) {
        if (n_in != 17 || in_sizes[0] != M * DM || out_size != M * DM || ws_size < WS_END) { fprintf(stderr, "kernel_launch: shape/workspace mismatch (n_in %d, in0 %d, out %d, ws %zu, need %zu)\n", n_in, n_in > 0 ? in_sizes[0] : -1, out_size, ws_size, (size_t)WS_END); grid = -1; return; }
        int dev = 0, cus = 0, per_cu = 0;
        if (hipGetDevice(&dev) != hipSuccess || hipDeviceGetAttribute(&cus, hipDeviceAttributeMultiprocessorCount, dev) != hipSuccess) { grid = -1; return; }
        if (hipFuncSetAttribute((const void*)mega_fwd, hipFuncAttributeMaxDynamicSharedMemorySize, LDS_BYTES) != hipSuccess) { fprintf(stderr, "kernel_launch: hipFuncSetAttribute failed\n"); grid = -1; return; }
        if (hipOccupancyMaxActiveBlocksPerMultiprocessor(&per_cu, (const void*)mega_fwd, NWAVES * 64, LDS_BYTES) != hipSuccess || per_cu < 1)
            fprintf(stderr, "kernel_launch: note: occupancy query reports %d workgroups per CU\n", per_cu);
        (void)hipGetLastError();
        grid = cus;
    }
    if (grid < 0) return;
    if (hipMemsetAsync((char*)d_ws + WS_CTL, 0, CTL_ZERO_BYTES, stream) != hipSuccess) return;
    Args a{};
    for (int i = 0; i < 17; ++i) a.in[i] = (const float*)d_in[i];
    a.out = (float*)d_out; a.ws = (unsigned char*)d_ws;
#if MK_PER_PHASE
    for (int p = 0; p < N_PHASES; ++p) { a.ph_lo = p; a.ph_hi = p + 1; hipLaunchKernelGGL(mega_fwd, dim3(grid), dim3(NWAVES * 64), LDS_BYTES, stream, a); }
#else
    a.ph_lo = 0; a.ph_hi = N_PHASES;
    hipLaunchKernelGGL(mega_fwd, dim3(grid), dim3(NWAVES * 64), LDS_BYTES, stream, a);
#endif
    const hipError_t le = hipPeekAtLastError();
    if (le != hipSuccess) fprintf(stderr, "kernel_launch: launch failed: %s\n", hipGetErrorName(le));
}
```

Measured before the change: 6.642 ms.

## Derive lane ids via mbcnt and pass wave index to cut VGPR pressure

Replaces threadIdx.x-derived lane and wave computations with mbcnt-based lane ids plus a uniform wave index passed into the GEMM, attention and barrier helpers. This keeps the wave index scalar and avoids holding a live threadIdx VGPR. The B-operand LDS offset becomes a scalar delta from the A offset. The gate epilogue's mid step is hoisted out of the mixed K-loop, which now runs as two non-unrolled loops, and the gate GEMM also sets the SC template flag. Together these aim to lower register use and code size in the persistent kernel, at the risk of changing scheduling in the hot K-loop.

```diff
diff --git a/kernel.hip b/kernel.hip
--- a/kernel.hip
+++ b/kernel.hip
@@ -24,6 +24,7 @@
 __host__ __device__ __forceinline__ void stage_rc(int b, int& R, int& C) { const int st = b / 1024, sb = b % 1024, swz = sb ^ (((sb >> 9) & 1) << 5); R = (st >> 1) * 16 + swz / 64; C = (st & 1) * 32 + (swz % 64) / 2; }
 __host__ __device__ __forceinline__ int perm32(int rho) { const int n = rho >> 4, i = rho & 15; return 8 * (i >> 2) + 4 * n + (i & 3); }
 
+__device__ __forceinline__ int lane_id() { int r; asm volatile("v_mbcnt_lo_u32_b32 %0, -1, 0\n\tv_mbcnt_hi_u32_b32 %0, -1, %0" : "=v"(r)); return r; }
 struct Unit { int pm, pn; };
 struct Gemm { const bf16_t* A; const bf16_t* Bt; int M, N, K, lda, ldb; };
 
@@ -74,9 +75,9 @@
 struct EpiG8 {
     static constexpr bool PERM = true, HAS_MID = false; static constexpr int NST = 16;
     unsigned char* zg; float sc;
-    __device__ __forceinline__ void operator()(const Acc& acc, const Unit& u, int, int, int, int) const {
-        int tz = threadIdx.x; asm volatile("" : "+v"(tz));
-        const int wid_ = tz >> 6, lane_ = tz & 63, wr = wid_ >> 2, wc = wid_ & 3, fr = lane_ & 15, fq = lane_ >> 4;
+    __device__ __forceinline__ void operator()(const Acc& acc, const Unit& u, int wr, int wc, int, int) const {
+        int lane_ = lane_id(); asm volatile("" : "+v"(lane_));
+        const int fr = lane_ & 15, fq = lane_ >> 4;
         unsigned char* zb = zg + (size_t)(u.pm * BM + wr * 64 + fr) * 8192 + u.pn * 256 + wc * 32 + 8 * fq;
 #pragma unroll
         for (int ai = 0; ai < 2; ++ai)
@@ -91,9 +92,9 @@
 struct EpiZ8 {
     static constexpr bool PERM = true, HAS_MID = false; static constexpr int NST = 16;
     bf16_t *zg, *zs, *zr; float sc;
-    __device__ __forceinline__ void operator()(const Acc& acc, const Unit& u, int, int, int, int) const {
-        int tz = threadIdx.x; asm volatile("" : "+v"(tz));
-        const int wid_ = tz >> 6, lane_ = tz & 63, wr = wid_ >> 2, wc = wid_ & 3, fr = lane_ & 15, fq = lane_ >> 4;
+    __device__ __forceinline__ void operator()(const Acc& acc, const Unit& u, int wr, int wc, int, int) const {
+        int lane_ = lane_id(); asm volatile("" : "+v"(lane_));
+        const int fr = lane_ & 15, fq = lane_ >> 4;
         const int pn = u.pn; bf16_t* base; int ldc, colt;
         if (pn < 6) { base = zs; ldc = 1536; colt = pn * 256; }
         else { base = zr; ldc = 256; colt = 0; }
@@ -176,8 +177,8 @@
     __device__ __forceinline__ static float pre(float z, float b) { return fminf(fmaxf(z + b, -40.f), 40.f); }
     __device__ __forceinline__ static float ratio(float za, float ba, float zb, float bb) { return SB * (1.0f + __expf(-pre(zb, bb))) * __builtin_amdgcn_rcpf(1.0f + __expf(-pre(za, ba))); }
     __device__ __forceinline__ static float sg(float z, float b) { return (1.0f / SB) * __builtin_amdgcn_rcpf(1.0f + __expf(-pre(z, b))); }
-    __device__ __forceinline__ void mid(Acc& acc, const Unit& u, int, int, int, int) const {
-        int tz = threadIdx.x; asm volatile("" : "+v"(tz));
+    __device__ __forceinline__ void mid(Acc& acc, const Unit& u, int wr_, int wc_, int, int) const {
+        int tz = (wr_ * 4 + wc_) * 64 + lane_id(); asm volatile("" : "+v"(tz));
         const int wid_ = tz >> 6, lane_ = tz & 63, wr = wid_ >> 2, wc = wid_ & 3, fr = lane_ & 15, fq = lane_ >> 4;
         const int row0 = u.pm * BM + wr * 64 + fr, col0 = u.pn * BM + wc * 32 + 8 * fq;
 #pragma unroll
@@ -320,8 +321,8 @@
 };
 
 template <class Epi, class Sched, bool ALIGN_EPI = false, bool SP2 = false, bool RELAX = true, bool FP8 = false, bool MIXED = false, bool SC = false>
-__device__ __forceinline__ void gemm_phase(PG8_LAS unsigned char* lds, const Gemm g, const Sched& S, const Epi& E) {
-    int tid_ = threadIdx.x; asm volatile("" : "+v"(tid_));
+__device__ __forceinline__ void gemm_phase(PG8_LAS unsigned char* lds, const Gemm g, const Sched& S, const Epi& E, const int wv) {
+    int tid_ = wv * 64 + lane_id(); asm volatile("" : "+v"(tid_));
     const int tid = tid_, wid = __builtin_amdgcn_readfirstlane(tid >> 6), lane = tid & 63, wr = wid >> 2, wc = wid & 3, fr = lane & 15, fq = lane >> 4;
     const int K = g.K, nt = K / BK; int tmid = nt / 2; if constexpr (MIXED) tmid = Epi::KSW;
     unsigned voffA, voffB;
@@ -332,13 +333,14 @@
     const size_t hsA = (size_t)HALF * g.lda * 2, hsB = (size_t)HALF * g.ldb * 2;
     const size_t tsA = 2 * hsA, tsB = 2 * hsB;
     const unsigned ldsw = (unsigned)wid * 1024u;
-    const int aoff = lds_byte(wr * 64 + fr, fq * 8), boff = lds_byte(wc * 32 + fr, fq * 8);
+    const int aoff = lds_byte(wr * 64 + fr, fq * 8);
+    const int dAB = __builtin_amdgcn_readfirstlane((wc * 4 - wr * 8) * 1024);
 #define PG8_SA(b, h) (((b) * 2 + (h)) * HTB)
 #define PG8_SB(b, h) ((4 + (b) * 2 + (h)) * HTB)
 #define PG8_STAGE(bufoff, gbase, X) do { _Pragma("unroll") for (int _i = 0; _i < 2; ++_i) \
         __builtin_amdgcn_global_load_lds((const unsigned*)((const char*)(gbase) + _i * d64##X + voff##X), (PG8_LAS unsigned*)(lds + (bufoff) + ldsw + _i * 8192), 16, 0, 0); } while (0)
 #define PG8_LDA(dst, b, h) do { _Pragma("unroll") for (int m = 0; m < 4; ++m) _Pragma("unroll") for (int k = 0; k < 2; ++k) dst[m][k] = *(const PG8_LAS bf16x8*)(lds + PG8_SA(b, h) + aoff + m * 2048 + k * 1024); } while (0)
-#define PG8_LDB(dst, b, h) do { _Pragma("unroll") for (int n = 0; n < 2; ++n) _Pragma("unroll") for (int k = 0; k < 2; ++k) dst[n][k] = *(const PG8_LAS bf16x8*)(lds + PG8_SB(b, h) + boff + n * 2048 + k * 1024); } while (0)
+#define PG8_LDB(dst, b, h) do { _Pragma("unroll") for (int n = 0; n < 2; ++n) _Pragma("unroll") for (int k = 0; k < 2; ++k) dst[n][k] = *(const PG8_LAS bf16x8*)(lds + PG8_SB(b, h) + dAB + aoff + n * 2048 + k * 1024); } while (0)
     typedef long l64x2 __attribute__((ext_vector_type(2)));
     typedef int i32x4 __attribute__((ext_vector_type(4))); typedef int i32x8 __attribute__((ext_vector_type(8)));
 #define PG8_MMA(ai, bj, At, Bt, F8) do { __builtin_amdgcn_s_setprio(1); \
@@ -391,7 +393,7 @@
             const char* a2 = last ? nA : cA + (size_t)(t + 2) * kstep; const char* b2 = last ? nB : cB + (size_t)(t + 2) * kstep; \
             const char* a3 = a2 + kstep; const char* b3 = b2 + kstep; \
             if (last && has_next) S.a_ready(nxt); \
-            if constexpr (Epi::HAS_MID) { if (t == tmid) E.mid(acc, cur, wr, wc, fr, fq); } \
+            if constexpr (Epi::HAS_MID && !MIXED) { if (t == tmid) E.mid(acc, cur, wr, wc, fr, fq); } \
             PG8_LDB(B0, 0, 0); PG8_LDB(B1, 0, 1); PG8_SCHED; PG8_LDA(At, 0, 0); PG8_STAGE(PG8_SA(1, 1), a1 + hsA, A); \
             asm volatile("s_waitcnt vmcnt(%0)" :: "n"(WV) : "memory"); PG8_WAIT_L(0); PG8_BAR; PG8_MMA(0, 0, At, B0, F8); PG8_MMA(0, 1, At, B1, F8); PG8_BAR; PG8_SCHED; \
             PG8_LDA(At, 0, 1); PG8_STAGE(PG8_SB(0, 0), b2, B); PG8_STAGE(PG8_SB(0, 1), b2 + hsB, B); PG8_STAGE(PG8_SA(0, 0), a2, A); \
@@ -400,7 +402,10 @@
             PG8_WAIT_V(8); PG8_WAIT_L(0); PG8_BAR; PG8_MMA(0, 0, At, B0, F8); PG8_MMA(0, 1, At, B1, F8); PG8_BAR; PG8_SCHED; \
             PG8_LDA(At, 1, 1); PG8_STAGE(PG8_SB(1, 0), b3, B); PG8_STAGE(PG8_SB(1, 1), b3 + hsB, B); PG8_STAGE(PG8_SA(1, 0), a3, A); \
             PG8_WAIT_V(8); PG8_WAIT_L(0); PG8_BAR; PG8_MMA(1, 0, At, B0, F8); PG8_MMA(1, 1, At, B1, F8); PG8_BAR; PG8_SCHED; } while (0)
-        if constexpr (MIXED) { static_assert(!RELAX && !FP8, "mixed K-loop: plain waits"); for (int tt = 0; tt < Epi::KSW; tt += 2) PG8_TRIP(tt, 8, false); for (int tt = Epi::KSW; tt < nt; tt += 2) PG8_TRIP(tt, 8, true); }
+        if constexpr (MIXED) { static_assert(!RELAX && !FP8, "mixed K-loop: plain waits");
+_Pragma("unroll 1") for (int tt = 0; tt < Epi::KSW; tt += 2) PG8_TRIP(tt, 8, false);
+            if constexpr (Epi::HAS_MID) E.mid(acc, cur, wr, wc, fr, fq);
+_Pragma("unroll 1") for (int tt = Epi::KSW; tt < nt; tt += 2) PG8_TRIP(tt, 8, true); }
         else if constexpr (RELAX) { PG8_TRIP(0, 8 + Epi::NST, FP8); for (int tt = 2; tt < nt; tt += 2) PG8_TRIP(tt, 8, FP8); }
         else { for (int tt = 0; tt < nt; tt += 2) PG8_TRIP(tt, 8, FP8); }
 #undef PG8_TRIP
@@ -533,14 +538,14 @@
 #define MLA_PIN2(a, b) asm volatile("" : "+v"(a), "+v"(b))
 
 __device__ __forceinline__ void attn_unit(const unsigned char* __restrict__ Q8, const unsigned char* __restrict__ K8, const unsigned char* __restrict__ Kr8,
-                                          const unsigned char* __restrict__ Vh, unsigned char* __restrict__ Ob, int seq, char* lds) {
-  const int tid = threadIdx.x, wid = tid >> 6, lane = tid & 63, r32 = lane & 31, hi = lane >> 5;
+                                          const unsigned char* __restrict__ Vh, unsigned char* __restrict__ Ob, int seq, char* lds, const int wv) {
+  const int tid = wv * 64 + pg8::lane_id(), wid = tid >> 6, lane = tid & 63, r32 = lane & 31, hi = lane >> 5;
   char* V_lds = lds; char* K_lds = lds + NVB * SHM_V;
   float* ws = (float*)(lds + NVB * SHM_V + 2 * SHM_K) + wid * 64; float* li_l = ws; float* al_l = ws + 32;
   float l_reg = 0; f32x16 o[4] = {}; l64x4 qv[3]; f32x16 mneg;
 #pragma unroll
   for (int r = 0; r < 16; ++r) mneg[r] = PLOG2;
-  { int tq = threadIdx.x; asm volatile("" : "+v"(tq));
+  { int tq = wv * 64 + pg8::lane_id(); asm volatile("" : "+v"(tq));
     const unsigned qoff = (unsigned)((tq >> 6) * QBLK + (tq & 31)) * (unsigned)LDQ8 + (unsigned)(((tq >> 5) & 1) * 8);
     const unsigned char* qp = Q8 + qoff;
 #pragma unroll
@@ -595,7 +600,7 @@
   pv_d0(o, vb0 + MLA_VNEXT(vo), pa0, pa1, pa2, pa3);
 #undef MLA_VNEXT
   if (hi == 0) li_l[r32] = l_reg; asm volatile("s_waitcnt lgkmcnt(0)" ::: "memory");
-  { int tz = threadIdx.x; asm volatile("" : "+v"(tz));
+  { int tz = wv * 64 + pg8::lane_id(); asm volatile("" : "+v"(tz));
     const int lane2 = tz & 63, r32b = lane2 & 31, hib = lane2 >> 5, widb = tz >> 6;
     unsigned char* Ow = Ob + (long)(widb * QBLK) * LDO + r32b;
 #pragma unroll
@@ -674,9 +679,9 @@
 #define XB_SPIN(cond, bar) do { unsigned _sp = 0; while (cond) { __builtin_amdgcn_s_sleep(1); \
     if ((++_sp & 255u) == 0u) { if (xb_ld(&(bar)[XB_TMO])) break; if (_sp > XB_SPIN_CAP) { atomicAdd(&(bar)[XB_TMO], 1u); break; } } } } while (0)
 struct XcdBarrier { unsigned* bar; unsigned x; volatile LAS unsigned* st; };
-__device__ __forceinline__ XcdBarrier xcd_barrier_post(unsigned* bar, volatile LAS unsigned* st) {
+__device__ __forceinline__ XcdBarrier xcd_barrier_post(unsigned* bar, volatile LAS unsigned* st, const int wv) {
     XcdBarrier b; b.bar = bar; b.x = xb_xcc_id(); b.st = st;
-    if (threadIdx.x == 0) (void)xb_add(&bar[XB_XCNT(b.x)], 1u);
+    if (wv == 0 && pg8::lane_id() == 0) (void)xb_add(&bar[XB_XCNT(b.x)], 1u);
     return b;
 }
 __device__ __forceinline__ void xcd_barrier_complete(unsigned* bar, unsigned x, unsigned& nloc, unsigned& nx) {
@@ -692,10 +697,10 @@
     }
     nloc = mine > 0u ? mine : 1u; nx = cnt > 0u ? cnt : 1u;
 }
-__device__ __forceinline__ void xcd_barrier(const XcdBarrier& b) {
+__device__ __forceinline__ void xcd_barrier(const XcdBarrier& b, const int wv) {
     asm volatile("s_waitcnt vmcnt(0)" ::: "memory");
     __syncthreads();
-    if (threadIdx.x == 0) {
+    if (wv == 0 && pg8::lane_id() == 0) {
         unsigned* bar = b.bar;
         __builtin_amdgcn_s_waitcnt(0);
         unsigned nloc = b.st[0], nx = b.st[1];
@@ -814,14 +819,15 @@
     for (int u = tid; u < (LDS_BYTES - LDSCTL_OFF) / 4; u += NWAVES * 64) ((LAS unsigned*)(L + LDSCTL_OFF))[u] = 0u;
     __syncthreads();
     XcdBarrier bar; bar.bar = (unsigned*)(ctl + CW_BAR); bar.x = 0; bar.st = nullptr;
-    if (!MK_PER_PHASE) bar = xcd_barrier_post((unsigned*)(ctl + CW_BAR), MISC + 8);
+    if (!MK_PER_PHASE) bar = xcd_barrier_post((unsigned*)(ctl + CW_BAR), MISC + 8, wave);
     const int lo = args.ph_lo, hi = args.ph_hi;
 #define IN(k) (lo <= (k) && (k) < hi)
-#define SEAM(k) do { if (IN(k) && IN((k) + 1)) xcd_barrier(bar); } while (0)
+#define SEAM(k) do { if (IN(k) && IN((k) + 1)) xcd_barrier(bar, wave); } while (0)
     const int gw = vcu * NWAVES + wave, NGW = G * NWAVES;
     if (!MK_PER_PHASE && tid == 0) { const unsigned xcc_ = xb_xcc_id(); MISC[16] = xcc_; MISC[17] = __hip_atomic_fetch_add((unsigned*)(ctl + CW_RANK + 64 * xcc_), 1u, RLX_AGENT); }
 
     if (IN(0)) for (int rep_ = 0; rep_ < DUP(0); ++rep_) {
+        int tz_ = pg8::lane_id(); asm volatile("" : "+v"(tz_)); const int lane = tz_;
         constexpr int T_IN = (DM / 64) * (IN_COLS / 64), T_BR = (CONV / 64) * (DM / 64), T_G = (DM / 64) * (DFF / 64);
         constexpr int T_QB = (QL / 64) * (NQ / 64), T_KVB = (KVL / 64) * (NKV / 64), T_OUT = (DM / 64) * (DM / 64), T_DN = (DFF / 64) * (DM / 64);
         constexpr int NT0 = T_IN + 2 * T_G + T_QB + T_KVB;
@@ -861,15 +867,15 @@
     if (IN(1)) for (int rep_ = 0; rep_ < DUP(1); ++rep_) {
         { pg8::Gemm g{(const bf16*)H8, (const bf16*)Wg8_t, M, 8192, DM / 2, DM / 2, DM / 2}; pg8::StaticOrder S; S.init(M, 8192, G, cx);
           pg8::EpiG8 E{(unsigned char*)zg, 1.0f / 64.0f};
-          pg8::gemm_phase<pg8::EpiG8, pg8::StaticOrder, true, true, false, true, false, true>(L + RING_OFF, g, S, E); }
+          pg8::gemm_phase<pg8::EpiG8, pg8::StaticOrder, true, true, false, true, false, true>(L + RING_OFF, g, S, E, wave); }
         { pg8::Gemm g{(const bf16*)H8, (const bf16*)(Wg8_t + (size_t)8192 * DM), M, 1792, DM / 2, DM / 2, DM / 2}; pg8::StaticOrder S; S.init(M, 1792, G, cx);
           pg8::EpiZ8 E{zg, zs, zr, 1.0f / 64.0f};
-          pg8::gemm_phase<pg8::EpiZ8, pg8::StaticOrder, true, true, false, true, false, true>(L + RING_OFF, g, S, E); }
+          pg8::gemm_phase<pg8::EpiZ8, pg8::StaticOrder, true, true, false, true, false, true>(L + RING_OFF, g, S, E, wave); }
         { pg8::Gemm g{RA, Win_t, M, 6144, DM, DM, DM}; pg8::StaticOrder S; S.init(M, 6144, G, cx);
           pg8::EpiBf16 E{zc, 6144, 1.0f};
-          pg8::gemm_phase<pg8::EpiBf16, pg8::StaticOrder, true, true>(L + RING_OFF, g, S, E); }
+          pg8::gemm_phase<pg8::EpiBf16, pg8::StaticOrder, true, true>(L + RING_OFF, g, S, E, wave); }
         { constexpr int T_BR = (CONV / 64) * (DM / 64), T_OUT = (DM / 64) * (DM / 64); const int rem = ((M / 256) * (1792 / 256)) % G, first = rem, nidle = G - first;
-          int tz = threadIdx.x; asm volatile("" : "+v"(tz)); const int lane = tz & 63, wave = __builtin_amdgcn_readfirstlane(tz >> 6);
+          int tz = pg8::lane_id(); asm volatile("" : "+v"(tz)); const int lane = tz;
           if (cx >= first) for (int it = (cx - first) * NWAVES + wave; it < 2 * T_BR + T_OUT; it += nidle * NWAVES) { int r = it;
               if (r < T_BR) { xpose_tile<J_BR>(w_branch, DM, r, Wbr_t, DM, 0, 0, nullptr, lane); continue; } r -= T_BR;
               if (r < T_BR) { xpose_tile_fp8<J8_KVB>(w_branch + (size_t)CONV * DM, DM, (r / (DM >> 6)) << 6, (r % (DM >> 6)) << 6, (unsigned char*)Wbr_t + 4096, DM * 2, 32.0f, lane); continue; } r -= T_BR;
@@ -878,6 +884,7 @@
     SEAM(1);
 
     if (IN(2)) for (int rep_ = 0; rep_ < DUP(2); ++rep_) {
+        int tz_ = pg8::lane_id(); asm volatile("" : "+v"(tz_)); const int lane = tz_;
         for (int m = gw; m < M; m += NGW) {
             const bf16* zrow = zs + (size_t)m * 1536;
             const v4u q0 = *(const GAS v4u*)(zrow + lane * 8), q1 = *(const GAS v4u*)(zrow + 512 + lane * 8), k0 = *(const GAS v4u*)(zrow + 1024 + lane * 8);
@@ -946,10 +953,10 @@
     if (IN(3)) for (int rep_ = 0; rep_ < DUP(3); ++rep_) {
         { pg8::Gemm g{(const bf16*)QN8, (const bf16*)Wqb8_t, M, NQ, QL / 2, QL / 2, QL / 2}; pg8::StaticOrder S; S.init(M, NQ, G, cx);
           pg8::EpiQ E{Q8, CS, mla::SCALE * 1.4426950408889634f / 32.0f};
-          pg8::gemm_phase<pg8::EpiQ, pg8::StaticOrder, true, true, false, true>(L + RING_OFF, g, S, E); }
+          pg8::gemm_phase<pg8::EpiQ, pg8::StaticOrder, true, true, false, true>(L + RING_OFF, g, S, E, wave); }
         { pg8::Gemm g{(const bf16*)KVN8, (const bf16*)Wkvb8_t, M, NKV, KVL / 2, KVL / 2, KVL / 2}; pg8::StaticOrder S; S.init(M, NKV, G, cx);
           pg8::EpiKV E{K8n, V8T, 1.0f / 16.0f};
-          pg8::gemm_phase<pg8::EpiKV, pg8::StaticOrder, true, true, false, true>(L + RING_OFF, g, S, E); }
+          pg8::gemm_phase<pg8::EpiKV, pg8::StaticOrder, true, true, false, true>(L + RING_OFF, g, S, E, wave); }
     }
     SEAM(3);
 
@@ -959,7 +966,7 @@
             const int bh = u >> 4, qb = u & 15, b = bh >> 4, h = bh & 15;
             const size_t q0 = (size_t)b * SEQ + (size_t)qb * 256, kbase = (size_t)b * SEQ;
             mla::attn_unit(Q8 + q0 * 3072 + h * 192, K8n + kbase * 2048 + h * 128, KR8 + kbase * 64, V8T + (size_t)bh * (64 * 8192),
-                           (unsigned char*)Y + q0 * (DM * 2) + 4096 + h * 128, SEQ, (char*)lds + RING_OFF);
+                           (unsigned char*)Y + q0 * (DM * 2) + 4096 + h * 128, SEQ, (char*)lds + RING_OFF, wave);
             __syncthreads();
         }
     }
@@ -968,19 +975,19 @@
     if (IN(5)) for (int rep_ = 0; rep_ < DUP(5); ++rep_) {
         pg8::Gemm g{Y, Wbr_t, M, DM, 3072, DM, DM}; pg8::StaticOrder S; S.init(M, DM, G, cx);
         pg8::EpiGate E{(const unsigned char*)zg, b_gate, RA};
-        pg8::gemm_phase<pg8::EpiGate, pg8::StaticOrder, true, true, false, false, true>(L + RING_OFF, g, S, E);
+        pg8::gemm_phase<pg8::EpiGate, pg8::StaticOrder, true, true, false, false, true, true>(L + RING_OFF, g, S, E, wave);
     }
     SEAM(5);
 
     if (IN(6)) for (int rep_ = 0; rep_ < DUP(6); ++rep_) {
         pg8::Gemm g{RA, Wout_t, M, DM, DM, DM, DM}; pg8::StaticOrder S; S.init(M, DM, G, cx);
         pg8::EpiRes1 E{x, H2, SLOTS, DM};
-        pg8::gemm_phase<pg8::EpiRes1, pg8::StaticOrder, true, true>(L + RING_OFF, g, S, E);
+        pg8::gemm_phase<pg8::EpiRes1, pg8::StaticOrder, true, true>(L + RING_OFF, g, S, E, wave);
     }
     SEAM(6);
 
     if (IN(7)) for (int rep_ = 0; rep_ < DUP(7); ++rep_) {
-        int tz_ = threadIdx.x; asm volatile("" : "+v"(tz_)); const int lane = tz_ & 63;
+        int tz_ = pg8::lane_id(); asm volatile("" : "+v"(tz_)); const int lane = tz_;
         for (int m = gw; m < M; m += NGW) { const float s = wave_sum(SLOTS[(size_t)m * 64 + lane]); if (lane == 0) INV[m] = 1.0f / sqrtf(s * (1.f / 4096.f) + RMS_EPS); }
     }
     SEAM(7);
@@ -988,9 +995,9 @@
     if (IN(8)) for (int rep_ = 0; rep_ < DUP(8); ++rep_) {
         pg8::Gemm g{H2, Wgu_t, M, NGU, DM, DM, DM}; pg8::StaticOrder S; S.init(M, NGU, G, cx);
         pg8::EpiSwiGLU E{ACT, DFF, INV};
-        pg8::gemm_phase<pg8::EpiSwiGLU, pg8::StaticOrder, true, true>(L + RING_OFF, g, S, E);
+        pg8::gemm_phase<pg8::EpiSwiGLU, pg8::StaticOrder, true, true>(L + RING_OFF, g, S, E, wave);
         { constexpr int T_DN = (DFF / 64) * (DM / 64); const int rem = S.nwg % G, first = rem, nidle = G - first;
-          int tz_ = threadIdx.x; asm volatile("" : "+v"(tz_)); const int lane = tz_ & 63;
+          int tz_ = pg8::lane_id(); asm volatile("" : "+v"(tz_)); const int lane = tz_;
           if (cx >= first) for (int it = (cx - first) * NWAVES + wave; it < T_DN; it += nidle * NWAVES) xpose_tile<J_DN>(w_ffn_down, DM, it, Wdn_t, DFF, 0, 0, nullptr, lane); }
     }
     SEAM(8);
@@ -998,12 +1005,12 @@
     if (IN(9)) for (int rep_ = 0; rep_ < DUP(9); ++rep_) {
         pg8::Gemm g{ACT, Wdn_t, M, DM, DFF, DFF, DFF}; pg8::StaticOrder S; S.init(M, DM, G, cx, 4);
         pg8::EpiResB E{H2, DM};
-        pg8::gemm_phase<pg8::EpiResB, pg8::StaticOrder, true, true>(L + RING_OFF, g, S, E);
+        pg8::gemm_phase<pg8::EpiResB, pg8::StaticOrder, true, true>(L + RING_OFF, g, S, E, wave);
     }
     SEAM(9);
 
     if (IN(10)) for (int rep_ = 0; rep_ < DUP(10); ++rep_) {
-        int tz_ = threadIdx.x; asm volatile("" : "+v"(tz_)); const int lane = tz_ & 63;
+        int tz_ = pg8::lane_id(); asm volatile("" : "+v"(tz_)); const int lane = tz_;
         for (int m = gw; m < M; m += NGW) {
             const GAS v4u* xr = (const GAS v4u*)(H2 + (size_t)m * DM) + lane; v4u v[8]; float s = 0.f;
 #pragma unroll
```

New measurement: 6.647 ms, median of 2. About the same (+0.1%).
